# Optimization experiments

Measured on AMD Instinct MI355X. Metric: run time of the kernel, lower is better.

## Reference

```python
"""Hybrid decoder layer: sandwich-normalised parallel token mixers (chunked causal gMLP spatial gating, MoBA block-sparse attention with T5 relative bias, 4-head cross-attention into memory) merged by per-channel sigmoid gates, followed by a sandwich-normalised SwiGLU FFN.

Inputs: x (BATCH, SEQ, D_MODEL), mem (BATCH, MEM_LEN, D_MODEL), per-layer parameters stacked on a leading DEPTH axis, shared T5 bias table rel_bias (REL_BUCKETS, MOBA_HEADS).
Output: (BATCH, SEQ, D_MODEL).
"""
import math
import jax, jax.numpy as jnp
from jax import lax
import numpy as np

D_MODEL = 1024
BATCH = 16
SEQ = 2048
DEPTH = 1

MEM_LEN = 256
EPS = 1e-6
GMLP_GROUPS = 6
GMLP_GROUP_DIM = 128
GMLP_WIDTH = GMLP_GROUPS * GMLP_GROUP_DIM
CHUNK = 128
MOBA_HEADS = 12
HEAD_DIM = 64
MOBA_WIDTH = MOBA_HEADS * HEAD_DIM
MOBA_BLOCK = 256
MOBA_TOPK = 3
Q_CHUNK = 64
REL_BUCKETS = 32
REL_MAX_DIST = 128
MEM_HEADS = 4
MEM_HEAD_DIM = 128
MEM_WIDTH = MEM_HEADS * MEM_HEAD_DIM
N_BRANCHES = 3
D_FF = -(-8 * D_MODEL // (3 * 256)) * 256
IN_WIDTH = 2 * GMLP_WIDTH + 3 * MOBA_WIDTH + MEM_WIDTH + N_BRANCHES * D_MODEL
NEG = -1e30


def rms_norm(x, g):
    xf = x.astype(jnp.float32)
    y = xf * lax.rsqrt(jnp.mean(xf * xf, axis=-1, keepdims=True) + EPS)
    return (y * g.astype(jnp.float32)).astype(x.dtype)


def layer_norm(x, g, b):
    xf = x.astype(jnp.float32)
    mu = jnp.mean(xf, axis=-1, keepdims=True)
    xc = xf - mu
    y = xc * lax.rsqrt(jnp.mean(xc * xc, axis=-1, keepdims=True) + EPS)
    return (y * g.astype(jnp.float32) + b.astype(jnp.float32)).astype(x.dtype)


def t5_bucket(dist):
    max_exact = REL_BUCKETS // 2
    n = jnp.maximum(dist, 0)
    nf = jnp.maximum(n, 1).astype(jnp.float32)
    large = max_exact + (jnp.log(nf / max_exact) / math.log(REL_MAX_DIST / max_exact)
                         * (REL_BUCKETS - max_exact)).astype(jnp.int32)
    large = jnp.minimum(large, REL_BUCKETS - 1)
    return jnp.where(n < max_exact, n, large)


def gmlp_branch(u, v, ln_g, ln_b, w_s, b_s):
    B, S, _ = v.shape
    u = jax.nn.gelu(u)
    v = layer_norm(jax.nn.gelu(v), ln_g, ln_b)
    vc = v.reshape(B, S // CHUNK, CHUNK, GMLP_GROUPS, GMLP_GROUP_DIM)
    causal = jnp.tril(jnp.ones((CHUNK, CHUNK), dtype=bool))
    ws = jnp.where(causal[None], w_s, jnp.zeros_like(w_s))
    mixed = jnp.einsum('gts,bcsgd->bctgd', ws, vc) + b_s.T[None, None, :, :, None]
    return u * mixed.reshape(B, S, GMLP_WIDTH)


def moba_attention(q, k, v, rel_bias):
    B, H, S, d = q.shape
    n_blk = -(-S // MOBA_BLOCK)
    pad = n_blk * MOBA_BLOCK - S
    kp = jnp.pad(k, ((0, 0), (0, 0), (0, pad), (0, 0)))
    vp = jnp.pad(v, ((0, 0), (0, 0), (0, pad), (0, 0)))
    kb = kp.reshape(B, H, n_blk, MOBA_BLOCK, d)
    vb = vp.reshape(B, H, n_blk, MOBA_BLOCK, d)
    kmean = jnp.mean(kb.astype(jnp.float32), axis=3)
    gate = jnp.einsum('bhsd,bhnd->bhsn', q.astype(jnp.float32), kmean)
    cur = jnp.arange(S) // MOBA_BLOCK
    past = jnp.arange(n_blk)[None, :] < cur[:, None]
    gate = jnp.where(past[None, None], gate, NEG)
    k_sel = min(MOBA_TOPK, n_blk)
    _, idx = lax.top_k(gate, k_sel)

    n_qc = S // Q_CHUNK
    qs = q.reshape(B, H, n_qc, Q_CHUNK, d).transpose(0, 2, 1, 3, 4).reshape(B * n_qc, H, Q_CHUNK, d)
    ids = idx.reshape(B, H, n_qc, Q_CHUNK, k_sel).transpose(0, 2, 1, 3, 4).reshape(B * n_qc, H, Q_CHUNK, k_sel)
    bids = jnp.repeat(jnp.arange(B), n_qc)
    cids = jnp.tile(jnp.arange(n_qc), B)
    bias_h = rel_bias.T.astype(jnp.float32)
    h_ix = jnp.arange(H)
    blk_ar = jnp.arange(MOBA_BLOCK)

    def one_chunk(args):
        qc, ic, b, c = args
        kb_b = kb[b]
        vb_b = vb[b]
        t = c * Q_CHUNK + jnp.arange(Q_CHUNK)
        own = (c * Q_CHUNK) // MOBA_BLOCK
        k_g = kb_b[h_ix[:, None, None], ic]
        v_g = vb_b[h_ix[:, None, None], ic]
        key_pos = ic[..., None] * MOBA_BLOCK + blk_ar
        s_sel = jnp.einsum('hqd,hqknd->hqkn', qc, k_g).astype(jnp.float32)
        s_sel = s_sel + bias_h[h_ix[:, None, None, None], t5_bucket(t[None, :, None, None] - key_pos)]
        valid = ic < own
        s_sel = jnp.where(valid[..., None], s_sel, NEG)
        k_o = lax.dynamic_index_in_dim(kb_b, own, axis=1, keepdims=False)
        v_o = lax.dynamic_index_in_dim(vb_b, own, axis=1, keepdims=False)
        dist_o = t[:, None] - (own * MOBA_BLOCK + blk_ar)[None, :]
        s_own = jnp.einsum('hqd,hnd->hqn', qc, k_o).astype(jnp.float32) + bias_h[:, t5_bucket(dist_o)]
        s_own = jnp.where((dist_o >= 0)[None], s_own, NEG)
        logits = jnp.concatenate([s_sel.reshape(H, Q_CHUNK, k_sel * MOBA_BLOCK), s_own], axis=-1)
        p = jax.nn.softmax(logits, axis=-1)
        p_sel = p[..., :k_sel * MOBA_BLOCK].reshape(H, Q_CHUNK, k_sel, MOBA_BLOCK).astype(v.dtype)
        p_own = p[..., k_sel * MOBA_BLOCK:].astype(v.dtype)
        return jnp.einsum('hqkn,hqknd->hqd', p_sel, v_g) + jnp.einsum('hqn,hnd->hqd', p_own, v_o)

    out = lax.map(one_chunk, (qs, ids, bids, cids))
    return out.reshape(B, n_qc, H, Q_CHUNK, d).transpose(0, 2, 1, 3, 4).reshape(B, H, S, d)


def mem_attention(q, mem_n, w_kv):
    B, M, _ = mem_n.shape
    kv = mem_n @ w_kv
    k, v = jnp.split(kv, 2, axis=-1)
    k = k.reshape(B, M, MEM_HEADS, MEM_HEAD_DIM)
    v = v.reshape(B, M, MEM_HEADS, MEM_HEAD_DIM)
    s = jnp.einsum('bshd,bmhd->bhsm', q, k).astype(jnp.float32) * (MEM_HEAD_DIM ** -0.5)
    p = jax.nn.softmax(s, axis=-1).astype(v.dtype)
    return jnp.einsum('bhsm,bmhd->bshd', p, v)


def setup_inputs(seed: int = 0) -> dict:
    key = jax.random.key(seed)
    ks = jax.random.split(key, 24)
    f32 = jnp.float32

    def nrm(k, shape, scale):
        return jax.random.normal(k, shape, f32) * scale

    def gain(k, shape):
        return 1.0 + 0.05 * jax.random.normal(k, shape, f32)

    L, D = DEPTH, D_MODEL
    return {
        "x": nrm(ks[0], (BATCH, SEQ, D), 1.0),
        "mem": nrm(ks[1], (BATCH, MEM_LEN, D), 1.0),
        "ln_mix_pre": gain(ks[2], (L, D)),
        "ln_mix_post": gain(ks[3], (L, D)),
        "ln_ffn_pre": gain(ks[4], (L, D)),
        "ln_ffn_post": gain(ks[5], (L, D)),
        "ln_mem": gain(ks[6], (L, D)),
        "w_in": nrm(ks[7], (L, D, IN_WIDTH), D ** -0.5),
        "ln_v_gain": gain(ks[8], (L, GMLP_WIDTH)),
        "ln_v_bias": nrm(ks[9], (L, GMLP_WIDTH), 0.05),
        "w_spatial": nrm(ks[10], (L, GMLP_GROUPS, CHUNK, CHUNK), CHUNK ** -0.5),
        "b_spatial": 1.0 + nrm(ks[11], (L, GMLP_GROUPS, CHUNK), 0.1),
        "rel_bias": nrm(ks[12], (REL_BUCKETS, MOBA_HEADS), 0.5),
        "w_mem_kv": nrm(ks[13], (L, D, 2 * MEM_WIDTH), D ** -0.5),
        "w_branch_a": nrm(ks[14], (L, GMLP_WIDTH, D), GMLP_WIDTH ** -0.5),
        "w_branch_b": nrm(ks[15], (L, MOBA_WIDTH, D), MOBA_WIDTH ** -0.5),
        "w_branch_c": nrm(ks[16], (L, MEM_WIDTH, D), MEM_WIDTH ** -0.5),
        "w_out": nrm(ks[17], (L, D, D), D ** -0.5),
        "w_ffn_gate": nrm(ks[18], (L, D, D_FF), D ** -0.5),
        "w_ffn_up": nrm(ks[19], (L, D, D_FF), D ** -0.5),
        "w_ffn_down": nrm(ks[20], (L, D_FF, D), D_FF ** -0.5),
    }


def reference(x, mem, ln_mix_pre, ln_mix_post, ln_ffn_pre, ln_ffn_post, ln_mem, w_in,
              ln_v_gain, ln_v_bias, w_spatial, b_spatial, rel_bias, w_mem_kv,
              w_branch_a, w_branch_b, w_branch_c, w_out, w_ffn_gate, w_ffn_up, w_ffn_down):
    B, S, D = x.shape
    split_at = np.cumsum([GMLP_WIDTH, GMLP_WIDTH, MOBA_WIDTH, MOBA_WIDTH, MOBA_WIDTH, MEM_WIDTH]).tolist()
    for l in range(DEPTH):
        h = rms_norm(x, ln_mix_pre[l])
        proj = h @ w_in[l]
        a_u, a_v, b_q, b_k, b_v, c_q, g_logit = jnp.split(proj, split_at, axis=-1)
        a_out = gmlp_branch(a_u, a_v, ln_v_gain[l], ln_v_bias[l], w_spatial[l], b_spatial[l])
        to_heads = lambda t: t.reshape(B, S, MOBA_HEADS, HEAD_DIM).transpose(0, 2, 1, 3)
        b_att = moba_attention(to_heads(b_q) * (HEAD_DIM ** -0.5), to_heads(b_k), to_heads(b_v), rel_bias)
        b_out = b_att.transpose(0, 2, 1, 3).reshape(B, S, MOBA_WIDTH)
        mem_n = rms_norm(mem, ln_mem[l])
        c_out = mem_attention(c_q.reshape(B, S, MEM_HEADS, MEM_HEAD_DIM), mem_n, w_mem_kv[l]).reshape(B, S, MEM_WIDTH)
        gates = jax.nn.sigmoid(g_logit).reshape(B, S, N_BRANCHES, D)
        merged = (gates[:, :, 0] * (a_out @ w_branch_a[l])
                  + gates[:, :, 1] * (b_out @ w_branch_b[l])
                  + gates[:, :, 2] * (c_out @ w_branch_c[l]))
        x = x + rms_norm(merged @ w_out[l], ln_mix_post[l])
        h2 = rms_norm(x, ln_ffn_pre[l])
        f = (jax.nn.silu(h2 @ w_ffn_gate[l]) * (h2 @ w_ffn_up[l])) @ w_ffn_down[l]
        x = x + rms_norm(f, ln_ffn_post[l])
    return x
```

## Files before the change

kernel.hip:

```cpp
#include <hip/hip_runtime.h>
#include <hip/hip_cooperative_groups.h>
#include <cstdio>
#include <cstdint>
namespace cg = cooperative_groups;

typedef unsigned short bf16;
typedef unsigned v4u __attribute__((ext_vector_type(4)));
typedef float f32x4 __attribute__((ext_vector_type(4)));
#define LAS __attribute__((address_space(3)))
#define GAS __attribute__((address_space(1)))

constexpr int BATCH = 16, SEQ = 2048, DM = 1024, T = BATCH * SEQ;
constexpr int MEMLEN = 256, TM = BATCH * MEMLEN;
constexpr int CHUNK = 128;
constexpr int NH = 12, MBLK = 256, NBLK = SEQ / MBLK;
constexpr int MH = 4;
constexpr int DFF = 2816, INW = 7424;
constexpr float EPS = 1e-6f;
constexpr float LOG2E = 1.4426950408889634f;
constexpr float C2Q = 0.125f * LOG2E;
constexpr float C2M = 0.08838834764831845f * LOG2E;

constexpr size_t MiB = 1u << 20;
constexpr size_t DO_H = 0;
constexpr size_t DO_MEMN = 64 * MiB;
constexpr size_t DO_WCAT = 72 * MiB;
constexpr size_t DO_WOUT = 76 * MiB;
constexpr size_t DO_WGU = 78 * MiB;
constexpr size_t DO_WD = 89 * MiB;
constexpr size_t WS_CTL = 0;
constexpr size_t WS_KMEAN = 256 * 1024;
constexpr size_t WS_WIN = 1 * MiB;
constexpr size_t WS_WKV = 16 * MiB;
constexpr size_t WS_MEMKV = 18 * MiB;
constexpr size_t WS_MIX = 26 * MiB;
constexpr size_t WS_GV = 154 * MiB;
constexpr size_t WS_KB = 202 * MiB;
constexpr size_t WS_VB = 250 * MiB;
constexpr size_t WS_GATES = 298 * MiB;
constexpr size_t WS_Y = 26 * MiB;
constexpr size_t WS_HID = 26 * MiB;
constexpr size_t WS_F = 202 * MiB;
constexpr size_t WS_H2 = 320 * MiB;
constexpr size_t WS_X1 = 384 * MiB;
constexpr size_t WS_NEED = 512 * MiB;

__device__ __forceinline__ float bf2f(bf16 v) { return __uint_as_float((unsigned)v << 16); }
__device__ __forceinline__ unsigned f2bf(float f) { unsigned u = __float_as_uint(f); return (u + 0x7fffu + ((u >> 16) & 1u)) >> 16; }
__device__ __forceinline__ unsigned pk2(float lo, float hi) { return f2bf(lo) | (f2bf(hi) << 16); }
__device__ __forceinline__ float wave_sum(float v) {
#pragma unroll
    for (int o = 1; o < 64; o <<= 1) v += __shfl_xor(v, o);
    return v;
}
__device__ __forceinline__ float wave_max(float v) {
#pragma unroll
    for (int o = 1; o < 64; o <<= 1) v = fmaxf(v, __shfl_xor(v, o));
    return v;
}
__device__ __forceinline__ float fast_sigmoid(float x) { return __builtin_amdgcn_rcpf(1.0f + __builtin_amdgcn_exp2f(-LOG2E * x)); }
__device__ __forceinline__ float gelu_tanh(float x) {
    const float u = 0.7978845608028654f * (x + 0.044715f * x * x * x);
    return x * __builtin_amdgcn_rcpf(1.0f + __builtin_amdgcn_exp2f(-2.0f * LOG2E * u));
}
__device__ __forceinline__ int t5_bucket(int n) {
    if (n < 16) return n;
    int large = 16 + (int)(logf((float)n / 16.0f) / 2.0794415416798357f * 16.0f);
    return large < 31 ? large : 31;
}
namespace pg8 {
#define PG8_LAS __attribute__((address_space(3)))
typedef unsigned short bf16_t;
typedef short bf16x8 __attribute__((ext_vector_type(8)));
typedef float f32x4 __attribute__((ext_vector_type(4)));
typedef unsigned u32x4 __attribute__((ext_vector_type(4)));
constexpr int BM = 256, BK = 64, HALF = 128, HTB = HALF * BK * 2  , STAGE_BYTES = 8 * HTB, NXCD = 8, WGM = 8;

__host__ __device__ __forceinline__ int lds_byte(int r, int c) { const int st = (r >> 4) * 2 + (c >> 5), rr = r & 15, cc = c & 31, ob = rr * 64 + cc * 2; return st * 1024 + (ob ^ (((ob >> 9) & 1) << 5)); }
__host__ __device__ __forceinline__ void stage_rc(int b, int& R, int& C) { const int st = b / 1024, sb = b % 1024, swz = sb ^ (((sb >> 9) & 1) << 5); R = (st >> 1) * 16 + swz / 64; C = (st & 1) * 32 + (swz % 64) / 2; }
__host__ __device__ __forceinline__ int perm32(int rho) { const int n = rho >> 4, i = rho & 15; return 8 * (i >> 2) + 4 * n + (i & 3); }

struct Unit { int pm, pn; };
struct Gemm { const bf16_t* A; const bf16_t* Bt; int M, N, K; };

struct StaticOrder {
    int nM, nN, nwg, G, c;
    __host__ __device__ void init(int M, int N, int G_, int c_) { nM = M / BM; nN = N / BM; nwg = nM * nN; G = G_; c = c_; }
    __host__ __device__ bool next(int i, Unit& u) const {
        const long L = (long)i * G + c; if (L >= nwg) return false;
        int wgid = (int)L; { const int q = nwg / NXCD, r = nwg % NXCD, xcd = wgid % NXCD, off = wgid / NXCD; wgid = (xcd < r ? xcd * (q + 1) : r * (q + 1) + (xcd - r) * q) + off; }
        const int nig = WGM * nN, gid = wgid / nig, fm = gid * WGM, gsz = (nM - fm) < WGM ? (nM - fm) : WGM;
        u.pm = fm + ((wgid % nig) % gsz); u.pn = (wgid % nig) / gsz; return true;
    }
    __device__ __forceinline__ void a_ready(const Unit&) const {}
    __device__ __forceinline__ void done(const Unit&) const {}
};
#ifndef DBG_RAW
#define DBG_RAW 0
#endif
#ifndef DBG_NO_KMEAN
#define DBG_NO_KMEAN 0
#endif
typedef float f32x2_t __attribute__((ext_vector_type(2))); typedef __bf16 bf16x2_t __attribute__((ext_vector_type(2)));
__device__ __forceinline__ unsigned cvt_pk_bf16(float lo, float hi) { f32x2_t v = {lo, hi}; bf16x2_t b = __builtin_convertvector(v, bf16x2_t); return __builtin_bit_cast(unsigned, b); }

template <int ACT> __device__ __forceinline__ f32x4 act4(f32x4 v, float sc) {
    if (ACT == 0) return v * sc;
    f32x4 o;
#pragma unroll
    for (int j = 0; j < 4; ++j) o[j] = (ACT == 1) ? gelu_tanh(v[j]) : fast_sigmoid(v[j]);
    return o;
}
template <int ACT> __device__ __forceinline__ void store_tile_bf16(const f32x4 (&acc)[2][2][4][2], bf16_t* base, int ld, int row0, int col0, float sc) {
#pragma unroll
    for (int ai = 0; ai < 2; ++ai)
#pragma unroll
        for (int m = 0; m < 4; ++m) { bf16_t* rowp = base + (size_t)(row0 + ai * HALF + m * 16) * ld + col0;
#pragma unroll
            for (int bj = 0; bj < 2; ++bj) { const f32x4 v0 = act4<ACT>(acc[ai][bj][m][0], sc), v1 = act4<ACT>(acc[ai][bj][m][1], sc);
                u32x4 w; w.x = cvt_pk_bf16(v0[0], v0[1]); w.y = cvt_pk_bf16(v0[2], v0[3]); w.z = cvt_pk_bf16(v1[0], v1[1]); w.w = cvt_pk_bf16(v1[2], v1[3]);
                *(u32x4*)(rowp + bj * HALF) = w; } }
}
struct EpiProj {
    static constexpr bool PERM = true, AFTER_DRAIN = false;
    bf16_t *mix, *gv, *kb, *vb, *gates; float* kmean;
    __device__ __forceinline__ void operator()(const f32x4 (&acc)[2][2][4][2], const Unit& u, int wr, int wc, int fr, int fq) const {
        const int pn = u.pn, row0 = u.pm * BM + wr * 64 + fr, cw = wc * 32 + 8 * fq;
#if DBG_RAW
        if (pn < 3) store_tile_bf16<0>(acc, mix, 2048, row0, pn * 256 + cw, 1.f);
        else if (pn < 6) store_tile_bf16<0>(acc, gv, 768, row0, (pn - 3) * 256 + cw, 1.f);
        else if (pn < 9) store_tile_bf16<0>(acc, mix, 2048, row0, 768 + (pn - 6) * 256 + cw, 1.f);
#else
        if (pn < 3) store_tile_bf16<1>(acc, mix, 2048, row0, pn * 256 + cw, 1.f);
        else if (pn < 6) store_tile_bf16<1>(acc, gv, 768, row0, (pn - 3) * 256 + cw, 1.f);
        else if (pn < 9) store_tile_bf16<0>(acc, mix, 2048, row0, 768 + (pn - 6) * 256 + cw, C2Q);
#endif
        else if (pn < 12) {
            store_tile_bf16<0>(acc, kb, 768, row0, (pn - 9) * 256 + cw, 1.f);
#pragma unroll
            for (int bj = 0; bj < 2; ++bj)
#pragma unroll
                for (int n = 0; n < 2; ++n) { f32x4 s = (f32x4){0.f, 0.f, 0.f, 0.f};
#pragma unroll
                    for (int ai = 0; ai < 2; ++ai)
#pragma unroll
                        for (int m = 0; m < 4; ++m) s += acc[ai][bj][m][n];
#pragma unroll
                    for (int j = 0; j < 4; ++j) { float v = s[j]; v += __shfl_xor(v, 1); v += __shfl_xor(v, 2); v += __shfl_xor(v, 4); v += __shfl_xor(v, 8);
                        if (fr == 0 && !DBG_NO_KMEAN) atomicAdd(kmean + (size_t)u.pm * 768 + (pn - 9) * 256 + bj * HALF + cw + 4 * n + j, v * (1.0f / 256.0f)); } }
        }
        else if (pn < 15) store_tile_bf16<0>(acc, vb, 768, row0, (pn - 12) * 256 + cw, 1.f);
#if DBG_RAW
        else if (pn < 17) store_tile_bf16<0>(acc, mix, 2048, row0, 1536 + (pn - 15) * 256 + cw, 1.f);
        else store_tile_bf16<0>(acc, gates, 3072, row0, (pn - 17) * 256 + cw, 1.f);
#else
        else if (pn < 17) store_tile_bf16<0>(acc, mix, 2048, row0, 1536 + (pn - 15) * 256 + cw, C2M);
        else store_tile_bf16<2>(acc, gates, 3072, row0, (pn - 17) * 256 + cw, 1.f);
#endif
    }
};
struct EpiBf16Plain {
    static constexpr bool PERM = true, AFTER_DRAIN = false;
    bf16_t* O; int ld;
    __device__ __forceinline__ void operator()(const f32x4 (&acc)[2][2][4][2], const Unit& u, int wr, int wc, int fr, int fq) const {
        store_tile_bf16<0>(acc, O, ld, u.pm * BM + wr * 64 + fr, u.pn * BM + wc * 32 + 8 * fq, 1.f);
    }
};
struct EpiF32 {
    static constexpr bool PERM = false, AFTER_DRAIN = false;
    float* O; int ld;
    __device__ __forceinline__ void operator()(const f32x4 (&acc)[2][2][4][2], const Unit& u, int wr, int wc, int fr, int fq) const {
        const int row0 = u.pm * BM + wr * 64 + fr, col0 = u.pn * BM + wc * 32 + 4 * fq;
#pragma unroll
        for (int ai = 0; ai < 2; ++ai)
#pragma unroll
            for (int m = 0; m < 4; ++m) { float* rowp = O + (size_t)(row0 + ai * HALF + m * 16) * ld + col0;
#pragma unroll
                for (int bj = 0; bj < 2; ++bj)
#pragma unroll
                    for (int n = 0; n < 2; ++n) *(f32x4*)(rowp + bj * HALF + n * 16) = acc[ai][bj][m][n]; }
    }
};
struct EpiSwiGLU {
    static constexpr bool PERM = true, AFTER_DRAIN = false;
    bf16_t* O; int ld;
    __device__ __forceinline__ void operator()(const f32x4 (&acc)[2][2][4][2], const Unit& u, int wr, int wc, int fr, int fq) const {
        const int row0 = u.pm * BM + wr * 64 + fr, col0 = u.pn * HALF + wc * 32 + 8 * fq;
#pragma unroll
        for (int ai = 0; ai < 2; ++ai)
#pragma unroll
            for (int m = 0; m < 4; ++m) { f32x4 h[2];
#pragma unroll
                for (int n = 0; n < 2; ++n)
#pragma unroll
                    for (int j = 0; j < 4; ++j) { const float g = acc[ai][0][m][n][j]; h[n][j] = g * fast_sigmoid(g) * acc[ai][1][m][n][j]; }
                u32x4 w; w.x = cvt_pk_bf16(h[0][0], h[0][1]); w.y = cvt_pk_bf16(h[0][2], h[0][3]); w.z = cvt_pk_bf16(h[1][0], h[1][1]); w.w = cvt_pk_bf16(h[1][2], h[1][3]);
                *(u32x4*)(O + (size_t)(row0 + ai * HALF + m * 16) * ld + col0) = w; }
    }
};
struct EpiMerge {
    static constexpr bool PERM = true, AFTER_DRAIN = false;
    const bf16_t* gates; bf16_t* O;
    __device__ __forceinline__ bool want_mid(int t) const { return t == 12 || t == 24; }
    __device__ __forceinline__ void mid(f32x4 (&acc)[2][2][4][2], const Unit& u, int t, int wr, int wc, int fr, int fq) const {
        const int seg = (t == 12) ? 0 : 1;
        int row0 = u.pm * BM + wr * 64 + fr; asm volatile("" : "+v"(row0));
        const int col0 = u.pn * BM + wc * 32 + 8 * fq;
#pragma unroll
        for (int ai = 0; ai < 2; ++ai)
#pragma unroll
            for (int m = 0; m < 4; ++m) { const bf16_t* gp = gates + (size_t)(row0 + ai * HALF + m * 16) * 3072 + seg * 1024 + col0;
#pragma unroll
                for (int bj = 0; bj < 2; ++bj) { const u32x4 ga = *(const u32x4*)(gp + bj * HALF), gb = *(const u32x4*)(gp + 1024 + bj * HALF);
#pragma unroll
                    for (int e = 0; e < 8; ++e) { const unsigned wa = ga[e >> 1], wb = gb[e >> 1];
                        const float a = __uint_as_float((e & 1) ? (wa & 0xffff0000u) : (wa << 16)), b = __uint_as_float((e & 1) ? (wb & 0xffff0000u) : (wb << 16));
                        acc[ai][bj][m][e >> 2][e & 3] *= a * __builtin_amdgcn_rcpf(b); } } }
    }
    __device__ __forceinline__ void operator()(const f32x4 (&acc)[2][2][4][2], const Unit& u, int wr, int wc, int fr, int fq) const {
        int row0 = u.pm * BM + wr * 64 + fr; asm volatile("" : "+v"(row0));
        const int col0 = u.pn * BM + wc * 32 + 8 * fq;
#pragma unroll
        for (int ai = 0; ai < 2; ++ai)
#pragma unroll
            for (int m = 0; m < 4; ++m) { const size_t r = (size_t)(row0 + ai * HALF + m * 16);
#pragma unroll
                for (int bj = 0; bj < 2; ++bj) { const u32x4 ga = *(const u32x4*)(gates + r * 3072 + 2048 + col0 + bj * HALF); float o[8];
#pragma unroll
                    for (int e = 0; e < 8; ++e) { const unsigned wa = ga[e >> 1]; o[e] = acc[ai][bj][m][e >> 2][e & 3] * __uint_as_float((e & 1) ? (wa & 0xffff0000u) : (wa << 16)); }
                    u32x4 w; w.x = cvt_pk_bf16(o[0], o[1]); w.y = cvt_pk_bf16(o[2], o[3]); w.z = cvt_pk_bf16(o[4], o[5]); w.w = cvt_pk_bf16(o[6], o[7]);
                    *(u32x4*)(O + r * 1024 + col0 + bj * HALF) = w; } }
    }
};
template <class Epi, class Sched, bool ALIGN_EPI = false, bool SP2 = false, bool MID = false>
__device__ __forceinline__ void gemm_phase(PG8_LAS unsigned char* lds, const Gemm g, const Sched& S, const Epi& E, int wave_id) {
    int tid_ = wave_id * 64 + (int)__builtin_amdgcn_mbcnt_hi(~0u, __builtin_amdgcn_mbcnt_lo(~0u, 0u)); asm volatile("" : "+v"(tid_));
    const int tid = tid_, wid = __builtin_amdgcn_readfirstlane(tid >> 6), lane = tid & 63, wr = wid >> 2, wc = wid & 3, fr = lane & 15, fq = lane >> 4;
    const int K = g.K, nt = K / BK;
    unsigned voffA[2], voffB[2];
#pragma unroll
    for (int i = 0; i < 2; ++i) { int R, C; stage_rc(tid * 16 + i * 8192, R, C); const int Rb = Epi::PERM ? ((R & ~31) + perm32(R & 31)) : R;
        voffA[i] = (unsigned)(R * K + C) * 2u; voffB[i] = (unsigned)(Rb * K + C) * 2u; }
    const size_t kstep = (size_t)(BK * 2);
    const size_t hstep = (size_t)HALF * K * 2;
    const size_t tstep = 2 * hstep;
    const unsigned ldsw = (unsigned)wid * 1024u;
    const int aoff = lds_byte(wr * 64 + fr, fq * 8), boff = lds_byte(wc * 32 + fr, fq * 8);
#define PG8_SA(b, h) (((b) * 2 + (h)) * HTB)
#define PG8_SB(b, h) ((4 + (b) * 2 + (h)) * HTB)
#define PG8_STAGE(bufoff, gbase, voff) do { _Pragma("unroll") for (int _i = 0; _i < 2; ++_i) \
        __builtin_amdgcn_global_load_lds((const unsigned*)((const char*)(gbase) + (voff)[_i]), (PG8_LAS unsigned*)(lds + (bufoff) + ldsw + _i * 8192), 16, 0, 0); } while (0)
#define PG8_LDA(dst, b, h) do { _Pragma("unroll") for (int m = 0; m < 4; ++m) _Pragma("unroll") for (int k = 0; k < 2; ++k) dst[m][k] = *(const PG8_LAS bf16x8*)(lds + PG8_SA(b, h) + aoff + m * 2048 + k * 1024); } while (0)
#define PG8_LDB(dst, b, h) do { _Pragma("unroll") for (int n = 0; n < 2; ++n) _Pragma("unroll") for (int k = 0; k < 2; ++k) dst[n][k] = *(const PG8_LAS bf16x8*)(lds + PG8_SB(b, h) + boff + n * 2048 + k * 1024); } while (0)
#define PG8_MMA(ai, bj, At, Bt) do { __builtin_amdgcn_s_setprio(1); _Pragma("unroll") for (int m = 0; m < 4; ++m) _Pragma("unroll") for (int n = 0; n < 2; ++n) _Pragma("unroll") for (int k = 0; k < 2; ++k) \
        acc[ai][bj][m][n] = __builtin_amdgcn_mfma_f32_16x16x32_bf16(Bt[n][k], At[m][k], acc[ai][bj][m][n], 0, 0, 0); __builtin_amdgcn_s_setprio(0); } while (0)
#define PG8_WAIT_V(n) asm volatile("s_waitcnt vmcnt(" #n ")" ::: "memory")
#define PG8_WAIT_L(n) asm volatile("s_waitcnt lgkmcnt(" #n ")" ::: "memory")
#define PG8_BAR __builtin_amdgcn_s_barrier()
#define PG8_SCHED __builtin_amdgcn_sched_barrier(0)
    Unit cur, nxt; int ui = 0;
    if (!S.next(0, cur)) return;
    f32x4 acc[2][2][4][2];
#pragma unroll
    for (int a = 0; a < 2; ++a)
#pragma unroll
        for (int b = 0; b < 2; ++b)
#pragma unroll
            for (int m = 0; m < 4; ++m)
#pragma unroll
                for (int n = 0; n < 2; ++n) acc[a][b][m][n] = (f32x4){0.f, 0.f, 0.f, 0.f};
    bf16x8 At[4][2], B0[2][2], B1[2][2];
    const char* cA = (const char*)g.A + (size_t)cur.pm * tstep; const char* cB = (const char*)g.Bt + (size_t)cur.pn * tstep;
    S.a_ready(cur);
    if constexpr (SP2) {
        PG8_STAGE(PG8_SB(0, 0), cB, voffB); PG8_STAGE(PG8_SB(0, 1), cB + hstep, voffB); PG8_STAGE(PG8_SA(0, 0), cA, voffA); PG8_STAGE(PG8_SA(0, 1), cA + hstep, voffA);
        if (wr == 1) PG8_BAR;
        PG8_WAIT_V(2); PG8_BAR;
        PG8_STAGE(PG8_SB(1, 0), cB + kstep, voffB); PG8_STAGE(PG8_SA(1, 0), cA + kstep, voffA); PG8_STAGE(PG8_SB(1, 1), cB + hstep + kstep, voffB);
        PG8_WAIT_V(6); PG8_BAR;
    } else {
        PG8_STAGE(PG8_SB(0, 0), cB, voffB); PG8_STAGE(PG8_SA(0, 0), cA, voffA); PG8_STAGE(PG8_SB(0, 1), cB + hstep, voffB); PG8_STAGE(PG8_SA(0, 1), cA + hstep, voffA);
        if (wr == 1) PG8_BAR;
        PG8_WAIT_V(4); PG8_BAR;
        PG8_STAGE(PG8_SB(1, 0), cB + kstep, voffB); PG8_STAGE(PG8_SA(1, 0), cA + kstep, voffA); PG8_STAGE(PG8_SB(1, 1), cB + hstep + kstep, voffB);
        PG8_WAIT_V(6); PG8_BAR;
    }
    for (;;) {
        const bool has_next = S.next(ui + 1, nxt);
        const char* nA = has_next ? (const char*)g.A + (size_t)nxt.pm * tstep : cA; const char* nB = has_next ? (const char*)g.Bt + (size_t)nxt.pn * tstep : cB;
        for (int t = 0; t < nt; t += 2) {
            const bool last = (t == nt - 2);
            const char* a1 = cA + (size_t)(t + 1) * kstep;
            const char* a2 = last ? nA : cA + (size_t)(t + 2) * kstep; const char* b2 = last ? nB : cB + (size_t)(t + 2) * kstep;
            const char* a3 = a2 + kstep; const char* b3 = b2 + kstep;
            if (last && has_next) S.a_ready(nxt);
            if constexpr (SP2) {
            PG8_LDB(B0, 0, 0); PG8_LDB(B1, 0, 1); PG8_SCHED; PG8_LDA(At, 0, 0); PG8_STAGE(PG8_SA(1, 1), a1 + hstep, voffA);
            PG8_WAIT_V(8); PG8_WAIT_L(0); PG8_BAR; PG8_MMA(0, 0, At, B0); PG8_MMA(0, 1, At, B1); PG8_BAR; PG8_SCHED;
            PG8_LDA(At, 0, 1); PG8_STAGE(PG8_SB(0, 0), b2, voffB); PG8_STAGE(PG8_SB(0, 1), b2 + hstep, voffB); PG8_STAGE(PG8_SA(0, 0), a2, voffA);
            PG8_WAIT_V(8); PG8_WAIT_L(0); PG8_BAR; PG8_MMA(1, 0, At, B0); PG8_MMA(1, 1, At, B1); PG8_BAR; PG8_SCHED;
            PG8_LDB(B0, 1, 0); PG8_LDB(B1, 1, 1); PG8_SCHED; PG8_LDA(At, 1, 0); PG8_STAGE(PG8_SA(0, 1), a2 + hstep, voffA);
            PG8_WAIT_V(8); PG8_WAIT_L(0); PG8_BAR; PG8_MMA(0, 0, At, B0); PG8_MMA(0, 1, At, B1); PG8_BAR; PG8_SCHED;
            PG8_LDA(At, 1, 1); PG8_STAGE(PG8_SB(1, 0), b3, voffB); PG8_STAGE(PG8_SB(1, 1), b3 + hstep, voffB); PG8_STAGE(PG8_SA(1, 0), a3, voffA);
            PG8_WAIT_V(8); PG8_WAIT_L(0); PG8_BAR; PG8_MMA(1, 0, At, B0); PG8_MMA(1, 1, At, B1); PG8_BAR; PG8_SCHED;
            } else {
            PG8_LDB(B0, 0, 0); PG8_SCHED; PG8_LDA(At, 0, 0); PG8_STAGE(PG8_SA(1, 1), a1 + hstep, voffA);
            PG8_WAIT_L(8); PG8_BAR; PG8_WAIT_L(0); PG8_MMA(0, 0, At, B0); PG8_BAR; PG8_SCHED;
            PG8_LDB(B1, 0, 1); PG8_STAGE(PG8_SB(0, 0), b2, voffB);
            PG8_BAR; PG8_WAIT_L(0); PG8_MMA(0, 1, At, B1); PG8_BAR;
            PG8_LDA(At, 0, 1); PG8_STAGE(PG8_SA(0, 0), a2, voffA);
            PG8_BAR; PG8_WAIT_L(0); PG8_MMA(1, 0, At, B0); PG8_BAR; PG8_SCHED;
            PG8_STAGE(PG8_SB(0, 1), b2 + hstep, voffB);
            PG8_WAIT_V(6); PG8_BAR; PG8_MMA(1, 1, At, B1); PG8_BAR;
            PG8_LDB(B0, 1, 0); PG8_SCHED; PG8_LDA(At, 1, 0); PG8_STAGE(PG8_SA(0, 1), a2 + hstep, voffA);
            PG8_WAIT_L(8); PG8_BAR; PG8_WAIT_L(0); PG8_MMA(0, 0, At, B0); PG8_BAR; PG8_SCHED;
            PG8_LDB(B1, 1, 1); PG8_STAGE(PG8_SB(1, 0), b3, voffB);
            PG8_BAR; PG8_WAIT_L(0); PG8_MMA(0, 1, At, B1); PG8_BAR;
            PG8_LDA(At, 1, 1); PG8_STAGE(PG8_SA(1, 0), a3, voffA);
            PG8_BAR; PG8_WAIT_L(0); PG8_MMA(1, 0, At, B0); PG8_BAR; PG8_SCHED;
            PG8_STAGE(PG8_SB(1, 1), b3 + hstep, voffB);
            PG8_WAIT_V(6); PG8_BAR; PG8_MMA(1, 1, At, B1); PG8_BAR;
            }
            if constexpr (MID) { if (E.want_mid(t + 2)) E.mid(acc, cur, t + 2, wr, wc, fr, fq); }
        }
        if constexpr (ALIGN_EPI) { if (wr == 0) PG8_BAR; }
        if constexpr (!Epi::AFTER_DRAIN) { E(acc, cur, wr, wc, fr, fq); S.done(cur); }
        if (!has_next) break;
#pragma unroll
        for (int a = 0; a < 2; ++a)
#pragma unroll
            for (int b = 0; b < 2; ++b)
#pragma unroll
                for (int m = 0; m < 4; ++m)
#pragma unroll
                    for (int n = 0; n < 2; ++n) acc[a][b][m][n] = (f32x4){0.f, 0.f, 0.f, 0.f};
        cur = nxt; cA = nA; cB = nB; ++ui;
        if constexpr (ALIGN_EPI) { if (wr == 1) PG8_BAR; }
    }
    PG8_WAIT_V(0);
    if constexpr (!ALIGN_EPI) { if (wr == 0) PG8_BAR; }
    PG8_BAR;
    if constexpr (Epi::AFTER_DRAIN) { E.fused(acc, cur, wr, wc, fr, fq, lds, wid, lane); S.done(cur); }
#undef PG8_SA
#undef PG8_SB
#undef PG8_STAGE
#undef PG8_LDA
#undef PG8_LDB
#undef PG8_MMA
#undef PG8_WAIT_V
#undef PG8_WAIT_L
#undef PG8_BAR
#undef PG8_SCHED
}
}
#include <hip/hip_bf16.h>
#include <cmath>
namespace mattn {
using bf16=__hip_bfloat16;
using bf16x8=__attribute__((ext_vector_type(8)))short;
using s16x4=__attribute__((ext_vector_type(4)))short;
using f32x16=__attribute__((ext_vector_type(16)))float;
using u32x4=__attribute__((ext_vector_type(4)))unsigned;
typedef float f32x4_t __attribute__((ext_vector_type(4)));
constexpr int SEQ=2048,D=64,QP=2048,KP=768,QCOL=768,NHEADS=12;
constexpr int NW=8,QBLK=32,QB=QBLK*NW,KVBLK=64,NQB=SEQ/QB;
__device__ __forceinline__ int crow(int r,int hi){return (r&3)+8*(r>>2)+4*hi;}
#define SBAR() __builtin_amdgcn_sched_barrier(0)
constexpr int NSLOT=3, SLOTB=8192;
constexpr int LDS_K=0, LDS_V=NSLOT*SLOTB, LDS_WS=2*NSLOT*SLOTB, LDS_OST=LDS_WS+NW*64*4, LDS_TAB=LDS_OST+NW*4096, LDS_BYTES=LDS_TAB+2048;
constexpr float C2=0.125f*1.4426950408889634f;
__device__ __forceinline__ void glds16(const void*gsrc,unsigned lds_dst){unsigned keep;
  asm volatile("s_mov_b32 %0, m0\n\ts_mov_b32 m0, %2\n\ts_nop 0\n\tglobal_load_lds_dwordx4 %1, off\n\ts_mov_b32 m0, %0":"=&s"(keep):"v"(gsrc),"s"(lds_dst):"memory");}
__device__ __forceinline__ float max3f(float a,float b,float c){float r;asm("v_max3_f32 %0, %1, %2, %3":"=v"(r):"v"(a),"v"(b),"v"(c));return r;}
__device__ __forceinline__ float max2f(float a,float b){float r;asm("v_max_f32_e32 %0, %1, %2":"=v"(r):"v"(a),"v"(b));return r;}
__device__ __forceinline__ float fadd_s(float a,float b){float r;asm("v_add_f32_e32 %0, %1, %2":"=v"(r):"v"(a),"v"(b));return r;}
__device__ __forceinline__ float fsub_s(float a,float b){float r;asm("v_sub_f32_e32 %0, %1, %2":"=v"(r):"v"(a),"v"(b));return r;}
typedef float f32x2_t __attribute__((ext_vector_type(2))); typedef __bf16 bf16x2_t __attribute__((ext_vector_type(2)));
__device__ __forceinline__ unsigned cvtpk_s(float lo,float hi){f32x2_t v={lo,hi};bf16x2_t b=__builtin_convertvector(v,bf16x2_t);return __builtin_bit_cast(unsigned,b);}
#define WAIT_BAR(N) asm volatile("s_waitcnt vmcnt(" #N ") lgkmcnt(0)\n\ts_barrier":::"memory")

__device__ __forceinline__ void qkt(f32x16&p0,f32x16&p1,const char*Kslot,const bf16x8*qr,const f32x16&negm,int r32,int hi){
  const char*kb=Kslot+hi*1024+r32*16;
  #pragma unroll
  for(int d0=0;d0<4;++d0){
    const bf16x8 b0=*reinterpret_cast<const bf16x8*>(kb+d0*2048);
    const bf16x8 b1=*reinterpret_cast<const bf16x8*>(kb+d0*2048+512);
    if(d0==0){p0=__builtin_amdgcn_mfma_f32_32x32x16_bf16(b0,qr[0],negm,0,0,0);p1=__builtin_amdgcn_mfma_f32_32x32x16_bf16(b1,qr[0],negm,0,0,0);}
    else{p0=__builtin_amdgcn_mfma_f32_32x32x16_bf16(b0,qr[d0],p0,0,0,0);p1=__builtin_amdgcn_mfma_f32_32x32x16_bf16(b1,qr[d0],p1,0,0,0);}}
}
typedef __attribute__((address_space(3))) const char* lds_cptr;
typedef short v4i16_t __attribute__((ext_vector_type(4)));
__device__ __forceinline__ void kload8(bf16x8*kf,lds_cptr kp){
  kf[0]=*(const __attribute__((address_space(3))) bf16x8*)(kp);      kf[1]=*(const __attribute__((address_space(3))) bf16x8*)(kp+512);
  kf[2]=*(const __attribute__((address_space(3))) bf16x8*)(kp+2048); kf[3]=*(const __attribute__((address_space(3))) bf16x8*)(kp+2560);
  kf[4]=*(const __attribute__((address_space(3))) bf16x8*)(kp+4096); kf[5]=*(const __attribute__((address_space(3))) bf16x8*)(kp+4608);
  kf[6]=*(const __attribute__((address_space(3))) bf16x8*)(kp+6144); kf[7]=*(const __attribute__((address_space(3))) bf16x8*)(kp+6656);
}
__device__ __forceinline__ void kload2(bf16x8*kf,lds_cptr kp,int j){ kf[2*j]=*(const __attribute__((address_space(3))) bf16x8*)(kp+j*2048); kf[2*j+1]=*(const __attribute__((address_space(3))) bf16x8*)(kp+j*2048+512); }
__device__ __forceinline__ s16x4 vtr(lds_cptr p){ return __builtin_bit_cast(s16x4,__builtin_amdgcn_ds_read_tr16_b64_v4i16((__attribute__((address_space(3))) v4i16_t*)p)); }
__device__ __forceinline__ float rowmax(const f32x16&p0,const f32x16&p1){
  float a=max3f(p0[0],p0[1],p1[0]),b=max3f(p0[2],p0[3],p1[1]);a=max3f(a,p1[2],p1[3]);
  #pragma unroll
  for(int r=4;r<16;r+=4){a=max3f(a,p0[r],p0[r+1]);b=max3f(b,p0[r+2],p0[r+3]);a=max3f(a,p1[r],p1[r+1]);b=max3f(b,p1[r+2],p1[r+3]);}
  const float m=max2f(a,b);
  auto rr=__builtin_amdgcn_permlane32_swap(__float_as_uint(m),__float_as_uint(m),false,false);
  return max2f(__uint_as_float(rr[0]),__uint_as_float(rr[1]));
}
__device__ __forceinline__ void pv(f32x16*o,int vb,bf16x8 pa0,bf16x8 pa1,bf16x8 pa2,bf16x8 pa3){
  #pragma unroll
  for(int d0=0;d0<2;++d0){s16x4 lo[4],hi[4];
    #pragma unroll
    for(int ks=0;ks<4;++ks){
      asm volatile("ds_read_b64_tr_b16 %0,%1 offset:%c2":"=&v"(lo[ks]):"v"(vb),"i"(d0*4096+ks*1024):"memory");
      asm volatile("ds_read_b64_tr_b16 %0,%1 offset:%c2":"=&v"(hi[ks]):"v"(vb),"i"(d0*4096+ks*1024+512):"memory");}
    asm volatile("s_waitcnt lgkmcnt(0)":::"memory");SBAR();
    #define PK(k) (bf16x8){lo[k][0],lo[k][1],lo[k][2],lo[k][3],hi[k][0],hi[k][1],hi[k][2],hi[k][3]}
    o[d0]=__builtin_amdgcn_mfma_f32_32x32x16_bf16(pa0,PK(0),o[d0],0,0,0);
    o[d0]=__builtin_amdgcn_mfma_f32_32x32x16_bf16(pa1,PK(1),o[d0],0,0,0);
    o[d0]=__builtin_amdgcn_mfma_f32_32x32x16_bf16(pa2,PK(2),o[d0],0,0,0);
    o[d0]=__builtin_amdgcn_mfma_f32_32x32x16_bf16(pa3,PK(3),o[d0],0,0,0);
    #undef PK
  }
}

#ifndef ATTN_STORE16
#define ATTN_STORE16(p,v) (*(u32x4*)(p)=(v))
#endif
template<int THRL> __device__ __forceinline__ void attn_unit(int b,int h,int qb,const bf16*Q,const bf16*__restrict__ K,const bf16*__restrict__ V,bf16*O,const float*__restrict__ kmean,const float*__restrict__ relb,char*shm){
  const int tid=threadIdx.x,lane=tid&63,r32=lane&31,hi=lane>>5; const int wid=__builtin_amdgcn_readfirstlane(tid>>6);
  const long rowbase=(long)b*SEQ; const int q0=qb*QB;
  const bf16*Qw=Q+(rowbase+q0+wid*QBLK)*QP+QCOL+h*D;
  const bf16*Kh=K+rowbase*KP+h*D,*Vh=V+rowbase*KP+h*D;
  const unsigned lds0=(unsigned)(uintptr_t)shm;
  float*wsf=(float*)(shm+LDS_WS)+wid*64;
  float*tabR=(float*)(shm+LDS_TAB);
  { const int j_=tid, dist_=383-j_; float v_=-INFINITY; if(dist_>=0){ const int dd_=dist_<128?dist_:128; v_=relb[t5_bucket(dd_)*NHEADS+h]*1.4426950408889634f; } tabR[j_]=v_; }
  const float b31=relb[31*NHEADS+h]*1.4426950408889634f;
  const int qw0=q0+wid*QBLK;
  const bf16*ksrc=Kh+(long)lane*KP+wid*8;
  const bf16*vsrc=Vh+(long)(16*(wid&3)+(lane>>2))*KP+(wid>>2)*32+(lane&3)*8;
  const unsigned kdst=lds0+LDS_K+wid*1024, vdst=lds0+LDS_V+wid*1024;
  #define DMA_K(t,slot) glds16(ksrc+(long)(t)*KVBLK*KP,(unsigned)__builtin_amdgcn_readfirstlane(kdst+(slot)))
  #define DMA_V(t,slot) glds16(vsrc+(long)(t)*KVBLK*KP,(unsigned)__builtin_amdgcn_readfirstlane(vdst+(slot)))
  const int vb0=(int)(lds0+LDS_V)+((lane>>4)&1)*32+(lane&3)*8+(4*hi+((lane&15)>>2))*64;
  const char*Kbase=shm+LDS_K; bf16x8 kf[8];
  const lds_cptr shm3=(lds_cptr)shm; const lds_cptr kp0=shm3+LDS_K+hi*1024+r32*16; const lds_cptr vp0=shm3+LDS_V+((lane>>4)&1)*32+(lane&3)*8+(4*hi+((lane&15)>>2))*64;
  const int NT=(q0+QB)/KVBLK;
  DMA_K(0,0);DMA_V(0,0);DMA_K(1,SLOTB);
  bf16x8 qr[4];
  #pragma unroll
  for(int d0=0;d0<4;++d0)qr[d0]=*reinterpret_cast<const bf16x8*>(&Qw[(long)r32*QP+d0*16+hi*8]);
  unsigned sel=0u;
  if(qb>0){ float gt[7];
    _Pragma("unroll") for(int n=0;n<7;++n){ float a_=0.f; if(n<qb){ const float*km=kmean+n*768+8*hi;
        _Pragma("unroll") for(int d0=0;d0<4;++d0){ const f32x4_t k0=*(const f32x4_t*)(km+16*d0), k1=*(const f32x4_t*)(km+16*d0+4);
          _Pragma("unroll") for(int j=0;j<4;++j){ a_+=__uint_as_float(((unsigned)(unsigned short)qr[d0][j])<<16)*k0[j]; a_+=__uint_as_float(((unsigned)(unsigned short)qr[d0][j+4])<<16)*k1[j]; } }
        a_+=__shfl_xor(a_,32); } gt[n]=a_; }
    _Pragma("unroll") for(int n=0;n<7;++n) if(n<qb){ int rank=0;
      _Pragma("unroll") for(int m=0;m<7;++m) if(m!=n&&m<qb) rank+=(gt[m]>gt[n]||(gt[m]==gt[n]&&m<n))?1:0;
      if(rank<3) sel|=1u<<n; } }
  float mhat=0.f,l_reg=0.f;f32x16 o[2];o[0]=f32x16{};o[1]=f32x16{};f32x16 cin;
  const int qabs=qw0+r32; bool near_=false;
  #define TILE_SETUP(t) do{ const int k0_=64*(t); const bool above_=k0_>qw0+31, far_=(qw0-k0_-63)>=128; \
    const bool lsel_=((t)>=4*qb)||(((sel>>((t)>>2))&1u)!=0u); \
    const float c0_=(above_||!lsel_)?-INFINITY:((far_?b31:0.f)-mhat); \
    _Pragma("unroll") for(int r=0;r<16;++r)cin[r]=c0_; asm volatile("":"+v"(cin)); near_=!above_&&!far_; }while(0)
  #define NEARADD(P0,P1,t) do{ if(near_){ const float*tp_=tabR+(383-(qabs-64*(t)-4*hi)); \
    _Pragma("unroll") for(int r=0;r<16;++r){ P0[r]+=tp_[(r&3)+8*(r>>2)]; P1[r]+=tp_[(r&3)+8*(r>>2)+32]; } } }while(0)
  bool resc=false;
  #define START(P0,P1) do{ const float rm=rowmax(P0,P1); resc=false; \
    { const float dl=(rm==-INFINITY)?0.f:rm; mhat=fadd_s(mhat,dl);     \
      _Pragma("unroll") for(int r=0;r<16;++r){P0[r]=fsub_s(P0[r],dl);P1[r]=fsub_s(P1[r],dl);} } \
    _Pragma("unroll") for(int r=0;r<16;++r)P0[r]=__builtin_amdgcn_exp2f(P0[r]); }while(0)
  #define RESC() do{ if(resc){ asm volatile("s_waitcnt lgkmcnt(0)":::"memory"); \
      _Pragma("unroll") for(int d_=0;d_<2;++d_) _Pragma("unroll") for(int r=0;r<16;++r)o[d_][r]*=wsf[crow(r,hi)]; } }while(0)
  f32x16 pA0,pA1,pB0,pB1;
  int sl_prev=0,sl_cur=0,sl_next=SLOTB;
  #define ROT() do{sl_prev=sl_cur;sl_cur=sl_next;sl_next=(sl_next==(NSLOT-1)*SLOTB)?0:sl_next+SLOTB;}while(0)
  DMA_K(2,2*SLOTB);
  WAIT_BAR(3);
  TILE_SETUP(0); qkt(pA0,pA1,Kbase,qr,cin,r32,hi);asm volatile("s_nop 15\n\ts_nop 7":"+v"(pA0),"+v"(pA1));NEARADD(pA0,pA1,0);asm volatile("s_nop 1":"+v"(pA0),"+v"(pA1));
  START(pA0,pA1);
  _Pragma("unroll") for(int r=0;r<16;++r)pA1[r]=__builtin_amdgcn_exp2f(pA1[r]);
  WAIT_BAR(0);
  DMA_K(3,0);DMA_V(1,SLOTB);
  ROT();
  kload8(kf,kp0+sl_cur);
  WAIT_BAR(2);
  s16x4 vlo[8],vhi[8]; u32x4 pw0,pw1,pw2,pw3;
  #define PKW(P,B) cvtpk_s(P[B],P[B+1])
  #define PAF(k) __builtin_bit_cast(bf16x8,pw##k)
  #define VFR(i) (bf16x8){vlo[i][0],vlo[i][1],vlo[i][2],vlo[i][3],vhi[i][0],vhi[i][1],vhi[i][2],vhi[i][3]}
  #define PIN(x) asm volatile("":"+v"(x))
  #define MX3(a,b,c) __builtin_fmaxf(__builtin_fmaxf((a),(b)),(c))
  #define GAPA(MF,A0,A1,A2,A3,W0,W1,PW) do{ MF; sacc+=A0; sacc+=A1; sacc+=A2; sacc+=A3; PIN(sacc); W0; W1; PIN(PW); SBAR(); }while(0)
  #define EX(v) __builtin_amdgcn_exp2f(v)
  #define GAPB(MF,X,B) do{ MF; X[B]=EX(X[B]); X[B+1]=EX(X[B+1]); X[B+2]=EX(X[B+2]); X[B+3]=EX(X[B+3]); PIN(X); SBAR(); }while(0)
  #define VRD(i) do{ vlo[i]=vtr(vp_+(((i)>>2)*4096+((i)&3)*1024)); vhi[i]=vtr(vp_+(((i)>>2)*4096+((i)&3)*1024+512)); }while(0)
  #define KRD(G,j) do{ if(G){ kload2(kf,kp0+sl_next,j); SBAR(); } }while(0)
  #define STEP(C0,C1,P0,P1,t,GK,GV,GL) do{ TILE_SETUP(t); SBAR(); \
    const lds_cptr vp_=vp0+sl_prev; \
    VRD(0); SBAR(); float sacc=(P0[0]+P0[1]); \
    GAPA(C0=__builtin_amdgcn_mfma_f32_32x32x16_bf16(kf[0],qr[0],cin,0,0,0), P0[2],P0[3],P0[4],P0[5],     pw0[0]=PKW(P0,0), pw0[1]=PKW(P0,2), pw0); \
    VRD(4); SBAR(); GAPA(C1=__builtin_amdgcn_mfma_f32_32x32x16_bf16(kf[1],qr[0],cin,0,0,0), P0[6],P0[7],P0[8],P0[9],     pw0[2]=PKW(P0,4), pw0[3]=PKW(P0,6), pw0); \
    VRD(1); SBAR(); GAPA(C0=__builtin_amdgcn_mfma_f32_32x32x16_bf16(kf[2],qr[1],C0,0,0,0),   P0[10],P0[11],P0[12],P0[13], pw1[0]=PKW(P0,8), pw1[1]=PKW(P0,10), pw1); \
    VRD(5); SBAR(); GAPA(C1=__builtin_amdgcn_mfma_f32_32x32x16_bf16(kf[3],qr[1],C1,0,0,0),   P0[14],P0[15],P1[0],P1[1],   pw1[2]=PKW(P0,12),pw1[3]=PKW(P0,14), pw1); \
    VRD(2); SBAR(); GAPA(C0=__builtin_amdgcn_mfma_f32_32x32x16_bf16(kf[4],qr[2],C0,0,0,0),   P1[2],P1[3],P1[4],P1[5],     pw2[0]=PKW(P1,0), pw2[1]=PKW(P1,2), pw2); \
    VRD(6); SBAR(); GAPA(C1=__builtin_amdgcn_mfma_f32_32x32x16_bf16(kf[5],qr[2],C1,0,0,0),   P1[6],P1[7],P1[8],P1[9],     pw2[2]=PKW(P1,4), pw2[3]=PKW(P1,6), pw2); \
    VRD(3); SBAR(); GAPA(C0=__builtin_amdgcn_mfma_f32_32x32x16_bf16(kf[6],qr[3],C0,0,0,0),   P1[10],P1[11],P1[12],P1[13], pw3[0]=PKW(P1,8), pw3[1]=PKW(P1,10), pw3); \
    VRD(7); SBAR(); GAPA(C1=__builtin_amdgcn_mfma_f32_32x32x16_bf16(kf[7],qr[3],C1,0,0,0),   P1[14],P1[15],0.f,0.f,       pw3[2]=PKW(P1,12),pw3[3]=PKW(P1,14), pw3); \
    l_reg+=sacc; \
    if(GK){DMA_K((t)+3,sl_cur);} if(GV){DMA_V((t)+1,sl_next);} \
    NEARADD(C0,C1,t); \
    { float a=MX3(C0[0],C0[1],C1[0]),b=MX3(C0[2],C0[3],C1[1]); a=MX3(a,C1[2],C1[3]); \
      _Pragma("unroll") for(int r=4;r<16;r+=4){a=MX3(a,C0[r],C0[r+1]);b=MX3(b,C0[r+2],C0[r+3]);a=MX3(a,C1[r],C1[r+1]);b=MX3(b,C1[r+2],C1[r+3]);} \
      float rm=__builtin_fmaxf(a,b); { auto rr=__builtin_amdgcn_permlane32_swap(__float_as_uint(rm),__float_as_uint(rm),false,false); rm=__builtin_fmaxf(__uint_as_float(rr[0]),__uint_as_float(rr[1])); } \
      resc=false; \
      if(__builtin_expect(__any(rm>(float)THRL),0)){ const float dl=__builtin_fmaxf(rm,0.f); mhat+=dl; \
        _Pragma("unroll") for(int r=0;r<16;++r){C0[r]-=dl;C1[r]-=dl;} \
        const float f=__builtin_amdgcn_exp2f(-dl); l_reg*=f; if(hi==0)wsf[r32]=f; resc=true; } } \
    SBAR(); \
    GAPB(o[0]=__builtin_amdgcn_mfma_f32_32x32x16_bf16(PAF(0),VFR(0),o[0],0,0,0), C0,0); \
    GAPB(o[1]=__builtin_amdgcn_mfma_f32_32x32x16_bf16(PAF(0),VFR(4),o[1],0,0,0), C0,4); \
    KRD(GL,0); GAPB(o[0]=__builtin_amdgcn_mfma_f32_32x32x16_bf16(PAF(1),VFR(1),o[0],0,0,0), C0,8); \
    KRD(GL,1); GAPB(o[1]=__builtin_amdgcn_mfma_f32_32x32x16_bf16(PAF(1),VFR(5),o[1],0,0,0), C0,12); \
    KRD(GL,2); GAPB(o[0]=__builtin_amdgcn_mfma_f32_32x32x16_bf16(PAF(2),VFR(2),o[0],0,0,0), C1,0); \
    KRD(GL,3); GAPB(o[1]=__builtin_amdgcn_mfma_f32_32x32x16_bf16(PAF(2),VFR(6),o[1],0,0,0), C1,4); \
    GAPB(o[0]=__builtin_amdgcn_mfma_f32_32x32x16_bf16(PAF(3),VFR(3),o[0],0,0,0), C1,8); \
    GAPB(o[1]=__builtin_amdgcn_mfma_f32_32x32x16_bf16(PAF(3),VFR(7),o[1],0,0,0), C1,12); \
    }while(0)
  int t=1;
  for(;t+7<NT;t+=2){
    STEP(pB0,pB1,pA0,pA1,t,true,true,true);     WAIT_BAR(2); RESC(); ROT();
    STEP(pA0,pA1,pB0,pB1,t+1,true,true,true);   WAIT_BAR(2); RESC(); ROT();
  }
  #define ENDW(tt) do{ if((tt)+3<NT){WAIT_BAR(2);} else if((tt)+2<NT){WAIT_BAR(1);} else {WAIT_BAR(0);} }while(0)
  for(;t+1<NT;t+=2){
    STEP(pB0,pB1,pA0,pA1,t,(t+3<NT),(t+1<NT),(t+1<NT));       ENDW(t);   RESC(); ROT();
    STEP(pA0,pA1,pB0,pB1,t+1,(t+4<NT),(t+2<NT),(t+2<NT));     ENDW(t+1); RESC(); ROT();
  }
  STEP(pB0,pB1,pA0,pA1,NT-1,false,false,false); RESC();
  { float sacc=pB0[0]+pB0[1]; _Pragma("unroll") for(int r=2;r<16;++r)sacc+=pB0[r]; _Pragma("unroll") for(int r=0;r<16;++r)sacc+=pB1[r]; l_reg+=sacc;
    pw0=(u32x4){PKW(pB0,0),PKW(pB0,2),PKW(pB0,4),PKW(pB0,6)};pw1=(u32x4){PKW(pB0,8),PKW(pB0,10),PKW(pB0,12),PKW(pB0,14)};pw2=(u32x4){PKW(pB1,0),PKW(pB1,2),PKW(pB1,4),PKW(pB1,6)};pw3=(u32x4){PKW(pB1,8),PKW(pB1,10),PKW(pB1,12),PKW(pB1,14)};
    SBAR(); pv(o,vb0+sl_cur,PAF(0),PAF(1),PAF(2),PAF(3)); }
  #undef PKW
  #undef PAF
  #undef VFR
  #undef PIN
  #undef MX3
  #undef GAPA
  #undef GAPB
  #undef EX
  #undef VRD
  #undef KRD
  #undef STEP
  #undef ENDW
  {auto rr=__builtin_amdgcn_permlane32_swap(__float_as_uint(l_reg),__float_as_uint(l_reg),false,false);l_reg=__uint_as_float(rr[0])+__uint_as_float(rr[1]);}
  if(hi==0)wsf[32+r32]=l_reg;asm volatile("s_waitcnt lgkmcnt(0)":::"memory");
  float rli[16];
  #pragma unroll
  for(int r=0;r<16;++r)rli[r]=__builtin_amdgcn_rcpf(wsf[32+crow(r,hi)]);
  bf16*Ow=O+(rowbase+q0+wid*QBLK)*QP+QCOL+h*D;
  { bf16*stg=(bf16*)(shm+LDS_OST)+wid*2048;
    #pragma unroll
    for(int r=0;r<16;++r){const int orow=crow(r,hi);
      #pragma unroll
      for(int d0=0;d0<2;++d0)stg[orow*64+d0*32+r32]=__float2bfloat16(o[d0][r]*rli[r]);}
    asm volatile("s_waitcnt lgkmcnt(0)":::"memory");
    #pragma unroll
    for(int i=0;i<4;++i){const int row=i*8+(lane>>3),ch=lane&7; const u32x4 v=*(const u32x4*)(stg+row*64+ch*8); ATTN_STORE16(Ow+(long)row*QP+ch*8,v);} }
  asm volatile("s_waitcnt lgkmcnt(0)\n\ts_barrier":::"memory");
  #undef DMA_K
  #undef DMA_V
  #undef TILE_SETUP
  #undef NEARADD
  #undef START
  #undef RESC
  #undef ROT
}
constexpr int ATTN_LDS_BYTES=LDS_BYTES;
struct AttnTensors { const bf16* Q; const bf16* K; const bf16* V; bf16* O; const float* kmean; const float* relb; };
template<int THRL=8> __device__ __forceinline__ void attn_phase(char*lds,const AttnTensors&T,int vcu,int G){
  for(int p=vcu*3;p<768;p+=G*3){
    for(int i=0;i<3&&p+i<768;++i){ const int pr=p+i, bh=pr>>2, s=pr&3, b=bh/NHEADS, h=bh-b*NHEADS; const float*km=T.kmean+(long)b*8*768+h*64;
      attn_unit<THRL>(b,h,s,T.Q,T.K,T.V,T.O,km,T.relb,lds);
      attn_unit<THRL>(b,h,7-s,T.Q,T.K,T.V,T.O,km,T.relb,lds); } }
}
#undef SBAR
#undef WAIT_BAR
}
namespace mix2 {
typedef short bf16x8 __attribute__((ext_vector_type(8)));
typedef short s16x4 __attribute__((ext_vector_type(4)));
typedef float f32x16 __attribute__((ext_vector_type(16)));
typedef float f32x4v __attribute__((ext_vector_type(4)));
typedef unsigned u32x4 __attribute__((ext_vector_type(4)));
typedef unsigned u32x2 __attribute__((ext_vector_type(2)));
typedef __attribute__((address_space(3))) unsigned char* ldsp;
typedef __attribute__((address_space(3))) const unsigned char* ldscp;
__device__ __forceinline__ int crow(int r, int hi) { return (r & 3) + 8 * (r >> 2) + 4 * hi; }
__device__ __forceinline__ s16x4 vtr(ldscp p) { return __builtin_bit_cast(s16x4, __builtin_amdgcn_ds_read_tr16_b64_v4i16((__attribute__((address_space(3))) s16x4*)p)); }
__device__ __forceinline__ unsigned cvt2(float lo, float hi) { typedef float f2 __attribute__((ext_vector_type(2))); typedef __bf16 b2 __attribute__((ext_vector_type(2))); f2 v = {lo, hi}; b2 b = __builtin_convertvector(v, b2); return __builtin_bit_cast(unsigned, b); }
__device__ __forceinline__ float bflo(unsigned w) { return __uint_as_float(w << 16); }
__device__ __forceinline__ float bfhi(unsigned w) { return __uint_as_float(w & 0xffff0000u); }
#define MFMA32(a, b, c) __builtin_amdgcn_mfma_f32_32x32x16_bf16(a, b, c, 0, 0, 0)

constexpr int G_VN = 1024, G_W = 1024 + 32768;
__device__ __forceinline__ void gmlp_phase(ldsp lds, int wave, int vcu, int G, const bf16* gv, const float* gain, const float* bias, const float* wsp, const float* bsp, bf16* mix) {
    const int lane = (int)__builtin_amdgcn_mbcnt_hi(~0u, __builtin_amdgcn_mbcnt_lo(~0u, 0u)), tid = wave * 64 + lane, r32 = lane & 31, hi = lane >> 5;
    __attribute__((address_space(3))) float* stats = (__attribute__((address_space(3))) float*)lds;
    for (int chunk = vcu; chunk < T / CHUNK; chunk += G) {
        const int base = chunk * CHUNK;
        for (int rr = 0; rr < 16; ++rr) { const int row = wave * 16 + rr;
            const unsigned long long* gp = (const unsigned long long*)(gv + (size_t)(base + row) * 768) + lane;
            float v[12]; float s = 0.f;
#pragma unroll
            for (int j = 0; j < 3; ++j) { const unsigned long long w = gp[64 * j]; const unsigned lo = (unsigned)w, hw = (unsigned)(w >> 32);
                v[4 * j] = bflo(lo); v[4 * j + 1] = bfhi(lo); v[4 * j + 2] = bflo(hw); v[4 * j + 3] = bfhi(hw); s += (v[4 * j] + v[4 * j + 1]) + (v[4 * j + 2] + v[4 * j + 3]); }
            const float mu = wave_sum(s) * (1.f / 768.f); float q = 0.f;
#pragma unroll
            for (int j = 0; j < 12; ++j) { const float d = v[j] - mu; q += d * d; }
            const float rstd = rsqrtf(wave_sum(q) * (1.f / 768.f) + EPS);
            if (lane == 0) { stats[2 * row] = mu; stats[2 * row + 1] = rstd; } }
        __syncthreads();
        for (int g = 0; g < 6; ++g) {
#pragma unroll
            for (int k = 0; k < 4; ++k) { const int id = tid + 512 * k, s = id >> 4, c = id & 15, ch = g * 128 + c * 8;
                const u32x4 w = *(const u32x4*)(gv + (size_t)(base + s) * 768 + ch);
                const f32x4v g0 = *(const f32x4v*)(gain + ch), g1 = *(const f32x4v*)(gain + ch + 4), b0 = *(const f32x4v*)(bias + ch), b1 = *(const f32x4v*)(bias + ch + 4);
                const float mu = stats[2 * s], rs = stats[2 * s + 1];
                u32x4 o;
                o.x = cvt2((bflo(w.x) - mu) * rs * g0[0] + b0[0], (bfhi(w.x) - mu) * rs * g0[1] + b0[1]);
                o.y = cvt2((bflo(w.y) - mu) * rs * g0[2] + b0[2], (bfhi(w.y) - mu) * rs * g0[3] + b0[3]);
                o.z = cvt2((bflo(w.z) - mu) * rs * g1[0] + b1[0], (bfhi(w.z) - mu) * rs * g1[1] + b1[1]);
                o.w = cvt2((bflo(w.w) - mu) * rs * g1[2] + b1[2], (bfhi(w.w) - mu) * rs * g1[3] + b1[3]);
                *(__attribute__((address_space(3))) u32x4*)(lds + G_VN + (c >> 2) * 8192 + s * 64 + (c & 3) * 16) = o;
                const int t = s;
                const f32x4v w0 = *(const f32x4v*)(wsp + (size_t)g * 16384 + t * 128 + c * 8), w1 = *(const f32x4v*)(wsp + (size_t)g * 16384 + t * 128 + c * 8 + 4);
                float wv[8] = {w0[0], w0[1], w0[2], w0[3], w1[0], w1[1], w1[2], w1[3]};
#pragma unroll
                for (int j = 0; j < 8; ++j) if (c * 8 + j > t) wv[j] = 0.f;
                u32x4 ow; ow.x = cvt2(wv[0], wv[1]); ow.y = cvt2(wv[2], wv[3]); ow.z = cvt2(wv[4], wv[5]); ow.w = cvt2(wv[6], wv[7]);
                *(__attribute__((address_space(3))) u32x4*)(lds + G_W + t * 256 + ((c ^ (t & 15)) << 4)) = ow; }
            __syncthreads();
            const int tb = wave & 3, dh = wave >> 2;
            f32x16 acc0 = {}, acc1 = {};
            const int trow = 32 * tb + r32;
            ldscp vb = (ldscp)(lds + G_VN + (2 * dh) * 8192 + (8 * hi + ((lane & 15) >> 2)) * 64 + ((lane >> 4) & 1) * 32 + (lane & 3) * 8);
            for (int ks = 0; ks <= 2 * tb + 1; ++ks) {
                const bf16x8 a = *(__attribute__((address_space(3))) const bf16x8*)(lds + G_W + trow * 256 + (((2 * ks + hi) ^ (trow & 15)) << 4));
                const s16x4 l0 = vtr(vb + ks * 1024), h0 = vtr(vb + ks * 1024 + 256), l1 = vtr(vb + 8192 + ks * 1024), h1 = vtr(vb + 8192 + ks * 1024 + 256);
                const bf16x8 v0 = {l0[0], l0[1], l0[2], l0[3], h0[0], h0[1], h0[2], h0[3]}, v1 = {l1[0], l1[1], l1[2], l1[3], h1[0], h1[1], h1[2], h1[3]};
                acc0 = MFMA32(a, v0, acc0); acc1 = MFMA32(a, v1, acc1);
            }
#pragma unroll
            for (int r = 0; r < 16; ++r) { const int tl = 32 * tb + crow(r, hi); const float bs = bsp[g * CHUNK + tl];
                bf16* mp = mix + (size_t)(base + tl) * 2048 + g * 128 + dh * 64 + r32;
                mp[0] = (bf16)f2bf(bf2f(mp[0]) * (acc0[r] + bs)); mp[32] = (bf16)f2bf(bf2f(mp[32]) * (acc1[r] + bs)); }
            __syncthreads();
        }
    }
}

constexpr int M_V = 65536, M_WS = 131072, M_LDS = 131072 + 2048;
__device__ __forceinline__ void memattn_phase(ldsp lds, int wave, int vcu, int G, bf16* mix, const bf16* memkv) {
    const int lane = (int)__builtin_amdgcn_mbcnt_hi(~0u, __builtin_amdgcn_mbcnt_lo(~0u, 0u)), tid = wave * 64 + lane, r32 = lane & 31, hi = lane >> 5;
    __attribute__((address_space(3))) float* wsf = (__attribute__((address_space(3))) float*)(lds + M_WS) + wave * 64;
    for (int task = vcu; task < BATCH * MH * 4; task += G) {
        const int bh = task >> 2, jq = task & 3, b = bh >> 2, h = bh & 3;
#pragma unroll
        for (int k = 0; k < 8; ++k) { const int id = tid + 512 * k, row = id >> 4, c = id & 15;
            const bf16* src = memkv + (size_t)(b * MEMLEN + row) * 1024 + h * 128 + c * 8;
            const u32x4 kk = *(const u32x4*)src, vv = *(const u32x4*)(src + 512);
            *(__attribute__((address_space(3))) u32x4*)(lds + row * 256 + ((c ^ (row & 15)) << 4)) = kk;
            *(__attribute__((address_space(3))) u32x4*)(lds + M_V + (c >> 2) * 16384 + row * 64 + (c & 3) * 16) = vv; }
        __syncthreads();
        for (int qi = 0; qi < 2; ++qi) {
            const int t0 = b * SEQ + (2 * jq + qi) * 256 + wave * 32;
            bf16x8 qr[8];
#pragma unroll
            for (int d0 = 0; d0 < 8; ++d0) qr[d0] = *(const bf16x8*)(mix + (size_t)(t0 + r32) * 2048 + 1536 + h * 128 + d0 * 16 + hi * 8);
            f32x16 o[4]; o[0] = f32x16{}; o[1] = f32x16{}; o[2] = f32x16{}; o[3] = f32x16{};
            float mrow = -INFINITY, lsum = 0.f;
            ldscp vb = (ldscp)(lds + M_V + (4 * hi + ((lane & 15) >> 2)) * 64 + ((lane >> 4) & 1) * 32 + (lane & 3) * 8);
            for (int kc = 0; kc < 4; ++kc) {
                f32x16 p0 = {}, p1 = {};
                const int krow = kc * 64 + r32;
#pragma unroll
                for (int d0 = 0; d0 < 8; ++d0) { const int sw = ((2 * d0 + hi) ^ (r32 & 15)) << 4;
                    const bf16x8 k0 = *(__attribute__((address_space(3))) const bf16x8*)(lds + krow * 256 + sw), k1 = *(__attribute__((address_space(3))) const bf16x8*)(lds + (krow + 32) * 256 + sw);
                    p0 = MFMA32(k0, qr[d0], p0); p1 = MFMA32(k1, qr[d0], p1); }
                float mx = fmaxf(p0[0], p1[0]);
#pragma unroll
                for (int r = 1; r < 16; ++r) mx = fmaxf(mx, fmaxf(p0[r], p1[r]));
                mx = fmaxf(mx, __shfl_xor(mx, 32));
                const float mn = fmaxf(mrow, mx), alpha = __builtin_amdgcn_exp2f(mrow - mn); mrow = mn;
                float ps = 0.f;
#pragma unroll
                for (int r = 0; r < 16; ++r) { p0[r] = __builtin_amdgcn_exp2f(p0[r] - mn); p1[r] = __builtin_amdgcn_exp2f(p1[r] - mn); ps += p0[r] + p1[r]; }
                lsum = lsum * alpha + ps;
                if (hi == 0) wsf[r32] = alpha;
                u32x4 pw0, pw1, pw2, pw3;
                pw0 = (u32x4){cvt2(p0[0], p0[1]), cvt2(p0[2], p0[3]), cvt2(p0[4], p0[5]), cvt2(p0[6], p0[7])};
                pw1 = (u32x4){cvt2(p0[8], p0[9]), cvt2(p0[10], p0[11]), cvt2(p0[12], p0[13]), cvt2(p0[14], p0[15])};
                pw2 = (u32x4){cvt2(p1[0], p1[1]), cvt2(p1[2], p1[3]), cvt2(p1[4], p1[5]), cvt2(p1[6], p1[7])};
                pw3 = (u32x4){cvt2(p1[8], p1[9]), cvt2(p1[10], p1[11]), cvt2(p1[12], p1[13]), cvt2(p1[14], p1[15])};
                if (kc > 0) {
#pragma unroll
                    for (int r = 0; r < 16; ++r) { const float f = wsf[crow(r, hi)];
#pragma unroll
                        for (int dq = 0; dq < 4; ++dq) o[dq][r] *= f; } }
#pragma unroll
                for (int dq = 0; dq < 4; ++dq) {
#pragma unroll
                    for (int ks = 0; ks < 4; ++ks) { ldscp vp = vb + dq * 16384 + (kc * 64 + ks * 16) * 64;
                        const s16x4 l = vtr(vp), hh = vtr(vp + 512);
                        const bf16x8 vf = {l[0], l[1], l[2], l[3], hh[0], hh[1], hh[2], hh[3]};
                        const u32x4 pa = ks == 0 ? pw0 : (ks == 1 ? pw1 : (ks == 2 ? pw2 : pw3));
                        o[dq] = MFMA32(__builtin_bit_cast(bf16x8, pa), vf, o[dq]); } }
            }
            lsum += __shfl_xor(lsum, 32);
            if (hi == 0) wsf[32 + r32] = 1.0f / lsum;
#pragma unroll
            for (int r = 0; r < 16; ++r) { const float f = wsf[32 + crow(r, hi)];
                bf16* op = mix + (size_t)(t0 + crow(r, hi)) * 2048 + 1536 + h * 128 + r32;
#pragma unroll
                for (int dq = 0; dq < 4; ++dq) op[dq * 32] = (bf16)f2bf(o[dq][r] * f); }
        }
        __syncthreads();
    }
}
#undef MFMA32
}
typedef GAS unsigned gu32;
#define RLX_AGENT __ATOMIC_RELAXED, __HIP_MEMORY_SCOPE_AGENT
#define XB_TMO      128
#define XB_XCNT(j)  (256  + 64 * (j))
#define XB_XSUB(j)  (1280 + 64 * (j))
#define XB_XGEN(j)  (2304 + 64 * (j))
#define XB_TOP      3328
#define XB_TOPGEN   3392
#define XCD_BAR_WORDS 3456
#define XB_SPIN_CAP (1u << 18)

__device__ __forceinline__ unsigned xb_ld(unsigned* p)              { return __hip_atomic_load(p, __ATOMIC_RELAXED, __HIP_MEMORY_SCOPE_AGENT); }
__device__ __forceinline__ unsigned xb_add(unsigned* p, unsigned v) { return __hip_atomic_fetch_add(p, v, __ATOMIC_RELAXED, __HIP_MEMORY_SCOPE_AGENT); }
__device__ __forceinline__ unsigned xb_xcc_id() { return (unsigned)__builtin_amdgcn_s_getreg((3 << 11) | 20) & 0xFu; }
#define XB_SPIN(cond, bar) do { unsigned _sp = 0; while (cond) { __builtin_amdgcn_s_sleep(1); \
    if ((++_sp & 255u) == 0u) { if (xb_ld(&(bar)[XB_TMO])) break; if (_sp > XB_SPIN_CAP) { atomicAdd(&(bar)[XB_TMO], 1u); break; } } } } while (0)

struct XcdBarrier {
    unsigned* bar; unsigned x;
    volatile LAS unsigned* st;
};

__device__ __forceinline__ int xb_lane() { return (int)__builtin_amdgcn_mbcnt_hi(~0u, __builtin_amdgcn_mbcnt_lo(~0u, 0u)); }
__device__ __forceinline__ XcdBarrier xcd_barrier_post(unsigned* bar, volatile LAS unsigned* st, int wave_id) {
    XcdBarrier b; b.bar = bar; b.x = xb_xcc_id(); b.st = st;
    if (wave_id == 0 && xb_lane() == 0) (void)xb_add(&bar[XB_XCNT(b.x)], 1u);
    return b;
}
__device__ __forceinline__ void xcd_barrier_complete(unsigned* bar, unsigned x, unsigned& nloc, unsigned& nx) {
    const unsigned G = gridDim.x * gridDim.y * gridDim.z;
    unsigned sum, cnt, mine, sp = 0u;
    for (;;) {
        sum = 0u; cnt = 0u; mine = 0u;
#pragma unroll
        for (unsigned j = 0; j < 16; ++j) { const unsigned c = xb_ld(&bar[XB_XCNT(j)]); sum += c; cnt += (c > 0u) ? 1u : 0u; mine = (j == x) ? c : mine; }
        if (sum == G) break;
        __builtin_amdgcn_s_sleep(1);
        if ((++sp & 255u) == 0u) { if (xb_ld(&bar[XB_TMO])) break; if (sp > XB_SPIN_CAP) { atomicAdd(&bar[XB_TMO], 1u); break; } }
    }
    nloc = mine > 0u ? mine : 1u; nx = cnt > 0u ? cnt : 1u;
}

__device__ __forceinline__ void xcd_barrier(const XcdBarrier& b, int wave_id) {
    asm volatile("s_waitcnt vmcnt(0)" ::: "memory");
    __syncthreads();
    if (wave_id == 0 && xb_lane() == 0) {
        unsigned* bar = b.bar;
        __builtin_amdgcn_s_waitcnt(0);
        unsigned nloc = b.st[0], nx = b.st[1];
        if (nloc == 0u) { xcd_barrier_complete(bar, b.x, nloc, nx); b.st[0] = nloc; b.st[1] = nx; }
        const unsigned old = xb_add(&bar[XB_XSUB(b.x)], 1u);
        const unsigned gen = old / nloc;
        if (old + 1u == (gen + 1u) * nloc) {
            __builtin_amdgcn_fence(__ATOMIC_RELEASE, "agent");
            asm volatile("s_waitcnt vmcnt(0)" ::: "memory");
            const unsigned og = xb_add(&bar[XB_TOP], 1u);
            const unsigned tg = og / nx;
            if (og + 1u == (tg + 1u) * nx) xb_add(&bar[XB_TOPGEN], 1u);
            else XB_SPIN(xb_ld(&bar[XB_TOPGEN]) == tg, bar);
            __builtin_amdgcn_fence(__ATOMIC_ACQUIRE, "agent");
            xb_add(&bar[XB_XGEN(b.x)], 1u);
            asm volatile("s_waitcnt vmcnt(0)" ::: "memory");
        } else {
            XB_SPIN(xb_ld(&bar[XB_XGEN(b.x)]) == gen, bar);
            __builtin_amdgcn_fence(__ATOMIC_ACQUIRE, "agent");
            asm volatile("s_waitcnt vmcnt(0)" ::: "memory");
        }
    }
    __syncthreads();
}
#ifndef DBG_NAIVE_GMLP
#define DBG_NAIVE_GMLP 0
#endif
#ifndef DBG_NAIVE_MEMATTN
#define DBG_NAIVE_MEMATTN 0
#endif
#ifndef DBG_NAIVE_MOBA
#define DBG_NAIVE_MOBA 0
#endif
#ifndef DBG_P1
#define DBG_P1 3
#endif
constexpr int NWAVES = 8;
constexpr int RING_BYTES = 131072;
constexpr int LDS_BYTES = 147456;

struct Args { const float* in[21]; float* out; unsigned char* ws; int ph_lo, ph_hi; };

__device__ __forceinline__ int opq(int v) { asm volatile("" : "+v"(v)); return v; }
__device__ __forceinline__ int lane_id() { return (int)__builtin_amdgcn_mbcnt_hi(~0u, __builtin_amdgcn_mbcnt_lo(~0u, 0u)); }
struct Frame {
    LAS unsigned char* lds;
    int wave, vcu, G;
};

__device__ __forceinline__ void p0_transpose_item(const float* W, int K, int N, bf16* WT, int ldt, int col_off, int mode, LAS float* scr, int item, int lane) {
    const int nblk = N / 32, kb = item / nblk, nb = item % nblk, k0 = 64 * kb, n0 = 32 * nb;
#pragma unroll 8
    for (int i = 0; i < 32; ++i) { const int kk = 2 * i + (lane >> 5); scr[kk * 33 + (lane & 31)] = W[(size_t)(k0 + kk) * N + n0 + (lane & 31)]; }
    asm volatile("s_waitcnt lgkmcnt(0)" ::: "memory");
    const int c = lane & 7;
    const int rbase = mode ? ((n0 / 128) * 256 + (n0 % 128) + (mode == 2 ? 128 : 0)) : n0;
#pragma unroll
    for (int j = 0; j < 4; ++j) { const int n = (lane >> 3) + 8 * j; const LAS float* s = scr + (8 * c) * 33 + n;
        v4u o; o.x = pk2(s[0 * 33], s[1 * 33]); o.y = pk2(s[2 * 33], s[3 * 33]); o.z = pk2(s[4 * 33], s[5 * 33]); o.w = pk2(s[6 * 33], s[7 * 33]);
        *(v4u*)(WT + (size_t)(rbase + n) * ldt + col_off + k0 + 8 * c) = o; }
    asm volatile("s_waitcnt lgkmcnt(0)" ::: "memory");
}
__device__ __forceinline__ void rms_row_bf16(const float* xrow, const float* g, bf16* orow, int lane_) {
    const int lane = opq(lane_);
    const f32x4* xr = (const f32x4*)xrow + lane;
    f32x4 v[4]; float s = 0.f;
#pragma unroll
    for (int j = 0; j < 4; ++j) { v[j] = xr[64 * j]; s += (v[j].x * v[j].x + v[j].y * v[j].y) + (v[j].z * v[j].z + v[j].w * v[j].w); }
    const float r = rsqrtf(wave_sum(s) * (1.f / DM) + EPS);
    unsigned long long* o8 = (unsigned long long*)orow + lane;
#pragma unroll
    for (int j = 0; j < 4; ++j) { const f32x4 gg = ((const f32x4*)g)[lane + 64 * j];
        o8[64 * j] = (unsigned long long)pk2(v[j].x * r * gg.x, v[j].y * r * gg.y) | ((unsigned long long)pk2(v[j].z * r * gg.z, v[j].w * r * gg.w) << 32); }
}
__device__ __forceinline__ void post_norm_row(const float* xin, const float* y, const float* g1, float* x1out, const float* g2, bf16* h2, int lane_) {
    const int lane = opq(lane_);
    const f32x4* yr = (const f32x4*)y + lane; const f32x4* xr = (const f32x4*)xin + lane;
    f32x4 v[4]; float s = 0.f;
#pragma unroll
    for (int j = 0; j < 4; ++j) { v[j] = yr[64 * j]; s += (v[j].x * v[j].x + v[j].y * v[j].y) + (v[j].z * v[j].z + v[j].w * v[j].w); }
    const float r = rsqrtf(wave_sum(s) * (1.f / DM) + EPS);
    float s2 = 0.f;
#pragma unroll
    for (int j = 0; j < 4; ++j) { const f32x4 gg = ((const f32x4*)g1)[lane + 64 * j]; const f32x4 xx = xr[64 * j];
        v[j] = xx + v[j] * r * gg; ((f32x4*)x1out)[lane + 64 * j] = v[j];
        s2 += (v[j].x * v[j].x + v[j].y * v[j].y) + (v[j].z * v[j].z + v[j].w * v[j].w); }
    if (h2) {
        const float r2 = rsqrtf(wave_sum(s2) * (1.f / DM) + EPS);
        unsigned long long* o8 = (unsigned long long*)h2 + lane;
#pragma unroll
        for (int j = 0; j < 4; ++j) { const f32x4 gg = ((const f32x4*)g2)[lane + 64 * j];
            o8[64 * j] = (unsigned long long)pk2(v[j].x * r2 * gg.x, v[j].y * r2 * gg.y) | ((unsigned long long)pk2(v[j].z * r2 * gg.z, v[j].w * r2 * gg.w) << 32); }
    }
}

__device__ __forceinline__ void gmlp_body(Frame& F, const bf16* gv, const float* gain, const float* bias, const float* wsp, const float* bsp, bf16* mix) {
    LAS float* stats = (LAS float*)F.lds;
    LAS float* vn = (LAS float*)(F.lds + 1024);
    LAS float* wl = (LAS float*)(F.lds + 1024 + 65536);
    const int lane = opq(lane_id()), tid = F.wave * 64 + lane;
    for (int chunk = F.vcu; chunk < T / CHUNK; chunk += F.G) {
        const int base = chunk * CHUNK;
        for (int r = F.wave; r < CHUNK; r += NWAVES) {
            float v[12]; float s = 0.f;
#pragma unroll
            for (int j = 0; j < 12; ++j) { v[j] = bf2f(gv[(size_t)(base + r) * 768 + lane + 64 * j]); s += v[j]; }
            const float mu = wave_sum(s) * (1.f / 768.f); float q = 0.f;
#pragma unroll
            for (int j = 0; j < 12; ++j) { const float d = v[j] - mu; q += d * d; }
            const float rstd = rsqrtf(wave_sum(q) * (1.f / 768.f) + EPS);
            if (lane == 0) { stats[2 * r] = mu; stats[2 * r + 1] = rstd; }
        }
        __syncthreads();
        for (int g = 0; g < 6; ++g) {
            for (int i = tid; i < CHUNK * 128; i += NWAVES * 64) { const int s = i >> 7, d = i & 127, ch = g * 128 + d;
                vn[i] = (bf2f(gv[(size_t)(base + s) * 768 + ch]) - stats[2 * s]) * stats[2 * s + 1] * gain[ch] + bias[ch];
                wl[i] = wsp[(size_t)g * CHUNK * CHUNK + i]; }
            __syncthreads();
            const int d = tid & 127, tq = tid >> 7;
            for (int i = 0; i < 32; ++i) { const int tl = tq + 4 * i; float a = 0.f;
                for (int s = 0; s <= tl; ++s) a += wl[tl * 128 + s] * vn[s * 128 + d];
                a += bsp[g * CHUNK + tl];
                const size_t o = (size_t)(base + tl) * 2048 + g * 128 + d;
                mix[o] = (bf16)f2bf(bf2f(mix[o]) * a); }
            __syncthreads();
        }
    }
}
__device__ __forceinline__ void moba_body(Frame& F, bf16* mix, const bf16* kb, const bf16* vb, const float* kmean, const float* relb) {
    LAS float* lg = (LAS float*)F.lds + F.wave * 1024;
    const int lane = opq(lane_id());
    for (int w = F.vcu * NWAVES + F.wave; w < BATCH * NH * SEQ; w += F.G * NWAVES) {
        const int s = w % SEQ, bh = w / SEQ, h = bh % NH, b = bh / NH;
        const int t = b * SEQ + s, cur = s / MBLK;
        float q[64];
#pragma unroll
        for (int d = 0; d < 64; ++d) q[d] = bf2f(mix[(size_t)t * 2048 + 768 + h * 64 + d]);
        float gt[8];
#pragma unroll
        for (int n = 0; n < 8; ++n) { float a = 0.f;
            if (n < cur) { const float* km = kmean + (size_t)(b * NBLK + n) * 768 + h * 64;
#pragma unroll
                for (int d = 0; d < 64; ++d) a += q[d] * km[d]; }
            gt[n] = a; }
        unsigned sel = 0;
#pragma unroll
        for (int n = 0; n < 8; ++n) if (n < cur) { int rank = 0;
#pragma unroll
            for (int m = 0; m < 8; ++m) if (m < cur && m != n) rank += (gt[m] > gt[n] || (gt[m] == gt[n] && m < n)) ? 1 : 0;
            if (rank < 3) sel |= 1u << n; }
        int nslot = 0; float mx = -INFINITY;
        for (int n = 0; n <= cur; ++n) {
            if (n < cur && !((sel >> n) & 1u)) continue;
#pragma unroll
            for (int i = 0; i < 4; ++i) { const int j = lane + 64 * i, kp = n * MBLK + j, dist = s - kp; float l = -INFINITY;
                if (dist >= 0) { const bf16* kr = kb + (size_t)(b * SEQ + kp) * 768 + h * 64; float a = 0.f;
#pragma unroll
                    for (int d = 0; d < 64; ++d) a += q[d] * bf2f(kr[d]);
                    l = a + relb[t5_bucket(dist) * NH + h] * LOG2E; }
                lg[nslot * 256 + j] = l; mx = fmaxf(mx, l); }
            ++nslot;
        }
        mx = wave_max(mx);
        float sum = 0.f; const int nk = nslot * 256;
        for (int j = lane; j < nk; j += 64) { const float p = exp2f(lg[j] - mx); lg[j] = p; sum += p; }
        sum = wave_sum(sum);
        asm volatile("s_waitcnt lgkmcnt(0)" ::: "memory");
        float o = 0.f; int slot = 0;
        for (int n = 0; n <= cur; ++n) {
            if (n < cur && !((sel >> n) & 1u)) continue;
            const int jmax = (n == cur) ? (s - cur * MBLK + 1) : MBLK;
            for (int j = 0; j < jmax; ++j) o += lg[slot * 256 + j] * bf2f(vb[(size_t)(b * SEQ + n * MBLK + j) * 768 + h * 64 + lane]);
            ++slot;
        }
        mix[(size_t)t * 2048 + 768 + h * 64 + lane] = (bf16)f2bf(o / sum);
        asm volatile("s_waitcnt lgkmcnt(0)" ::: "memory");
    }
}
__device__ __forceinline__ void memattn_body(Frame& F, bf16* mix, const bf16* memkv) {
    LAS float* lg = (LAS float*)(F.lds + 32768) + F.wave * 256;
    const int lane = opq(lane_id());
    for (int w = F.vcu * NWAVES + F.wave; w < BATCH * MH * SEQ; w += F.G * NWAVES) {
        const int s = w % SEQ, bh = w / SEQ, h = bh % MH, b = bh / MH;
        const int t = b * SEQ + s;
        float mx = -INFINITY;
#pragma unroll
        for (int i = 0; i < 4; ++i) { const int m = lane + 64 * i;
            const bf16* kr = memkv + (size_t)(b * MEMLEN + m) * 1024 + h * 128; float a = 0.f;
            for (int d = 0; d < 128; ++d) a += bf2f(mix[(size_t)t * 2048 + 1536 + h * 128 + d]) * bf2f(kr[d]);
            lg[m] = a; mx = fmaxf(mx, a); }
        mx = wave_max(mx);
        float sum = 0.f;
#pragma unroll
        for (int i = 0; i < 4; ++i) { const int m = lane + 64 * i; const float p = exp2f(lg[m] - mx); lg[m] = p; sum += p; }
        sum = wave_sum(sum);
        asm volatile("s_waitcnt lgkmcnt(0)" ::: "memory");
        float o0 = 0.f, o1 = 0.f;
        for (int m = 0; m < MEMLEN; ++m) { const bf16* vr = memkv + (size_t)(b * MEMLEN + m) * 1024 + 512 + h * 128;
            const float p = lg[m]; o0 += p * bf2f(vr[lane]); o1 += p * bf2f(vr[lane + 64]); }
        mix[(size_t)t * 2048 + 1536 + h * 128 + lane] = (bf16)f2bf(o0 / sum);
        mix[(size_t)t * 2048 + 1536 + h * 128 + lane + 64] = (bf16)f2bf(o1 / sum);
        asm volatile("s_waitcnt lgkmcnt(0)" ::: "memory");
    }
}

__global__ void __launch_bounds__(NWAVES * 64, 2) mega_fwd(Args args) {
    extern __shared__ __attribute__((aligned(16))) unsigned char lds_raw[];
    cg::grid_group grid = cg::this_grid();
    Frame F;
    F.lds = (LAS unsigned char*)lds_raw;
    F.wave = __builtin_amdgcn_readfirstlane((int)threadIdx.x >> 6);
    F.G = gridDim.x; { const int bx = blockIdx.x; F.vcu = (F.G % 8 == 0) ? (bx % 8) * (F.G / 8) + bx / 8 : bx; }
    unsigned char* ws = args.ws; unsigned char* dob = (unsigned char*)args.out;
    const float* x = args.in[0]; const float* mem = args.in[1];
    const float *ln_mix_pre = args.in[2], *ln_mix_post = args.in[3], *ln_ffn_pre = args.in[4], *ln_ffn_post = args.in[5], *ln_mem = args.in[6];
    bf16* H = (bf16*)(dob + DO_H); bf16* MERGED = H; bf16* MEMN = (bf16*)(dob + DO_MEMN);
    bf16 *WCAT = (bf16*)(dob + DO_WCAT), *WOUT = (bf16*)(dob + DO_WOUT), *WGU = (bf16*)(dob + DO_WGU), *WD = (bf16*)(dob + DO_WD);
    bf16 *WIN = (bf16*)(ws + WS_WIN), *WKV = (bf16*)(ws + WS_WKV), *MEMKV = (bf16*)(ws + WS_MEMKV), *MIX = (bf16*)(ws + WS_MIX);
    bf16 *GV = (bf16*)(ws + WS_GV), *KB = (bf16*)(ws + WS_KB), *VB = (bf16*)(ws + WS_VB), *GATES = (bf16*)(ws + WS_GATES);
    float* KMEAN = (float*)(ws + WS_KMEAN);
    float *Y = (float*)(ws + WS_Y), *FF = (float*)(ws + WS_F), *X1 = (float*)(ws + WS_X1); bf16 *HID = (bf16*)(ws + WS_HID), *H2 = (bf16*)(ws + WS_H2);
    const int gw = F.vcu * NWAVES + F.wave, NGW = F.G * NWAVES;
    volatile LAS unsigned* MISC = (volatile LAS unsigned*)(F.lds + (LDS_BYTES - 64));
    if (F.wave == 0 && lane_id() == 0) { MISC[0] = 0u; MISC[1] = 0u; }
    __syncthreads();
    unsigned* barw = (unsigned*)(ws + WS_CTL) + 4096;
    XcdBarrier bar; bar.bar = barw; bar.x = 0; bar.st = MISC;

#define IN(k) (args.ph_lo <= (k) && (k) < args.ph_hi)
#define SEAM(k) do { if (IN(k) && IN((k) + 1)) { if ((k) == 0) { grid.sync(); bar = xcd_barrier_post(barw, MISC, F.wave); } else xcd_barrier(bar, F.wave); } } while (0)
    if (IN(0)) {
        LAS float* scr = (LAS float*)(F.lds + F.wave * 16384);
        const int lane0 = opq(lane_id());
        constexpr int I_IN = 16 * (INW / 32), I_KV = 16 * 32, I_A = 12 * 32, I_C = 8 * 32, I_O = 16 * 32, I_G = 16 * (DFF / 32), I_D = (DFF / 64) * 32;
        constexpr int NITEMS = I_IN + I_KV + 2 * I_A + I_C + I_O + 2 * I_G + I_D;
        for (int it = gw; it < NITEMS; it += NGW) {
            int r = it;
            if (r < I_IN) { p0_transpose_item(args.in[7], 1024, INW, WIN, 1024, 0, 0, scr, r, lane0); continue; } r -= I_IN;
            if (r < I_KV) { p0_transpose_item(args.in[13], 1024, 1024, WKV, 1024, 0, 0, scr, r, lane0); continue; } r -= I_KV;
            if (r < I_A) { p0_transpose_item(args.in[14], 768, 1024, WCAT, 2048, 0, 0, scr, r, lane0); continue; } r -= I_A;
            if (r < I_A) { p0_transpose_item(args.in[15], 768, 1024, WCAT, 2048, 768, 0, scr, r, lane0); continue; } r -= I_A;
            if (r < I_C) { p0_transpose_item(args.in[16], 512, 1024, WCAT, 2048, 1536, 0, scr, r, lane0); continue; } r -= I_C;
            if (r < I_O) { p0_transpose_item(args.in[17], 1024, 1024, WOUT, 1024, 0, 0, scr, r, lane0); continue; } r -= I_O;
            if (r < I_G) { p0_transpose_item(args.in[18], 1024, DFF, WGU, 1024, 0, 1, scr, r, lane0); continue; } r -= I_G;
            if (r < I_G) { p0_transpose_item(args.in[19], 1024, DFF, WGU, 1024, 0, 2, scr, r, lane0); continue; } r -= I_G;
            p0_transpose_item(args.in[20], DFF, 1024, WD, DFF, 0, 0, scr, r, lane0);
        }
        for (int m = gw; m < T; m += NGW) rms_row_bf16(x + (size_t)m * DM, ln_mix_pre, H + (size_t)m * DM, lane0);
        for (int m = gw; m < TM; m += NGW) rms_row_bf16(mem + (size_t)m * DM, ln_mem, MEMN + (size_t)m * DM, lane0);
        if (blockIdx.x == 0) for (int i = F.wave * 64 + lane0; i < XCD_BAR_WORDS; i += NWAVES * 64) barw[i] = 0u;
        for (int i = blockIdx.x * (NWAVES * 64) + F.wave * 64 + lane0; i < BATCH * NBLK * 768; i += F.G * NWAVES * 64) KMEAN[i] = 0.f;
    }
    SEAM(0);
    if (IN(1)) {
        pg8::Gemm g{H, WIN, T, INW, 1024}; pg8::StaticOrder S; S.init(T, INW, F.G, (int)blockIdx.x);
        pg8::EpiProj E{MIX, GV, KB, VB, GATES, KMEAN};
        if (DBG_P1 & 1) pg8::gemm_phase<pg8::EpiProj, pg8::StaticOrder, true, true>(F.lds, g, S, E, F.wave);
        pg8::Gemm g2{MEMN, WKV, TM, 1024, 1024}; pg8::StaticOrder S2; S2.init(TM, 1024, F.G, (int)blockIdx.x);
        pg8::EpiBf16Plain E2{MEMKV, 1024};
        if (DBG_P1 & 2) pg8::gemm_phase<pg8::EpiBf16Plain, pg8::StaticOrder, true, true>(F.lds, g2, S2, E2, F.wave);
    }
    SEAM(1);
    if (IN(2)) {
#if DBG_NAIVE_GMLP
    gmlp_body(F, GV, args.in[8], args.in[9], args.in[10], args.in[11], MIX);
#else
    mix2::gmlp_phase(F.lds, F.wave, F.vcu, F.G, GV, args.in[8], args.in[9], args.in[10], args.in[11], MIX);
#endif
#if DBG_NAIVE_MOBA
    moba_body(F, MIX, KB, VB, KMEAN, args.in[12]);
#else
    { __syncthreads();
      const mattn::AttnTensors AT{(const mattn::bf16*)MIX, (const mattn::bf16*)KB, (const mattn::bf16*)VB, (mattn::bf16*)MIX, KMEAN, args.in[12]};
      mattn::attn_phase<8>((char*)lds_raw, AT, F.vcu, F.G);
      __syncthreads(); }
#endif
#if DBG_NAIVE_MEMATTN
    memattn_body(F, MIX, MEMKV);
#else
    mix2::memattn_phase(F.lds, F.wave, F.vcu, F.G, MIX, MEMKV);
#endif
    }
    SEAM(2);
    if (IN(3)) {
        pg8::Gemm g{MIX, WCAT, T, 1024, 2048}; pg8::StaticOrder S; S.init(T, 1024, F.G, (int)blockIdx.x);
        pg8::EpiMerge E{GATES, MERGED};
        pg8::gemm_phase<pg8::EpiMerge, pg8::StaticOrder, true, true, true>(F.lds, g, S, E, F.wave);
    }
    SEAM(3);
    if (IN(4)) {
        pg8::Gemm g{MERGED, WOUT, T, 1024, 1024}; pg8::StaticOrder S; S.init(T, 1024, F.G, (int)blockIdx.x);
        pg8::EpiF32 E{Y, 1024};
        pg8::gemm_phase<pg8::EpiF32, pg8::StaticOrder, true, true>(F.lds, g, S, E, F.wave);
    }
    SEAM(4);
    if (IN(5)) for (int m = gw; m < T; m += NGW) post_norm_row(x + (size_t)m * DM, Y + (size_t)m * DM, ln_mix_post, X1 + (size_t)m * DM, ln_ffn_pre, H2 + (size_t)m * DM, lane_id());
    SEAM(5);
    if (IN(6)) {
        pg8::Gemm g{H2, WGU, T, 2 * DFF, 1024}; pg8::StaticOrder S; S.init(T, 2 * DFF, F.G, (int)blockIdx.x);
        pg8::EpiSwiGLU E{HID, DFF};
        pg8::gemm_phase<pg8::EpiSwiGLU, pg8::StaticOrder, true, true>(F.lds, g, S, E, F.wave);
    }
    SEAM(6);
    if (IN(7)) {
        pg8::Gemm g{HID, WD, T, 1024, DFF}; pg8::StaticOrder S; S.init(T, 1024, F.G, (int)blockIdx.x);
        pg8::EpiF32 E{FF, 1024};
        pg8::gemm_phase<pg8::EpiF32, pg8::StaticOrder, true, true>(F.lds, g, S, E, F.wave);
    }
    SEAM(7);
    if (IN(8)) for (int m = gw; m < T; m += NGW) post_norm_row(X1 + (size_t)m * DM, FF + (size_t)m * DM, ln_ffn_post, args.out + (size_t)m * DM, nullptr, nullptr, lane_id());
}

extern "C" void kernel_launch(void* const* d_in, const int* in_sizes, int n_in, void* d_out, int out_size, void* d_ws, size_t ws_size, hipStream_t stream) {
    static int grid = 0;
    if (grid == 0) {
        if (n_in != 21 || out_size != T * DM || ws_size < WS_NEED) { fprintf(stderr, "kernel_launch: unexpected shapes (n_in %d out %d ws %zu)\n", n_in, out_size, ws_size); grid = -1; return; }
        int dev = 0, cus = 0, per_cu = 0;
        if (hipGetDevice(&dev) != hipSuccess || hipDeviceGetAttribute(&cus, hipDeviceAttributeMultiprocessorCount, dev) != hipSuccess) { grid = -1; return; }
        if (hipFuncSetAttribute((const void*)mega_fwd, hipFuncAttributeMaxDynamicSharedMemorySize, LDS_BYTES) != hipSuccess) { fprintf(stderr, "kernel_launch: hipFuncSetAttribute failed\n"); grid = -1; return; }
        if (hipOccupancyMaxActiveBlocksPerMultiprocessor(&per_cu, (const void*)mega_fwd, NWAVES * 64, LDS_BYTES) != hipSuccess || per_cu < 1) { fprintf(stderr, "kernel_launch: occupancy query says %d\n", per_cu); per_cu = 1; }
        (void)hipGetLastError();
        grid = cus;
    }
    if (grid < 0) return;
    Args a{};
    for (int i = 0; i < 21; ++i) a.in[i] = (const float*)d_in[i];
    a.out = (float*)d_out; a.ws = (unsigned char*)d_ws;
#ifndef MK_PER_PHASE
#define MK_PER_PHASE 0
#endif
    if (MK_PER_PHASE) {
        for (int p = 0; p < 9; ++p) { a.ph_lo = p; a.ph_hi = p + 1; hipLaunchKernelGGL(mega_fwd, dim3(grid), dim3(NWAVES * 64), LDS_BYTES, stream, a); }
    } else {
        a.ph_lo = 0; a.ph_hi = 9;
        void* kargs[] = {&a};
        hipError_t e = hipLaunchCooperativeKernel((const void*)mega_fwd, dim3(grid), dim3(NWAVES * 64), kargs, LDS_BYTES, stream);
        if (e != hipSuccess) fprintf(stderr, "kernel_launch: cooperative launch failed: %s (grid %d)\n", hipGetErrorString(e), grid);
    }
}
```

Measured before the change: 1.789 ms.

## Tile gate layout, restage gMLP output via LDS, pack activations, drop first grid sync

Gate sigmoid outputs are now stored in a per-wave, per-tile contiguous layout, so the merge GEMM epilogue reads them with lane-contiguous vector loads instead of strided row accesses. The gMLP phase computes LayerNorm statistics in one pass over eight rows at a time, prefetches the next group's inputs, and stages results through LDS so the gated multiply writes coalesced 16-byte stores rather than scalar read-modify-writes. GELU and sigmoid use a paired exp2/rcp form. The barrier-word reset moves to a host memset before launch, which removes the initial grid.sync. Debug-only DUP_MASK repetition paths are also added; they are off by default.

```diff
diff --git a/kernel.hip b/kernel.hip
--- a/kernel.hip
+++ b/kernel.hip
@@ -104,12 +104,25 @@
 typedef float f32x2_t __attribute__((ext_vector_type(2))); typedef __bf16 bf16x2_t __attribute__((ext_vector_type(2)));
 __device__ __forceinline__ unsigned cvt_pk_bf16(float lo, float hi) { f32x2_t v = {lo, hi}; bf16x2_t b = __builtin_convertvector(v, bf16x2_t); return __builtin_bit_cast(unsigned, b); }
 
+typedef float f32x2 __attribute__((ext_vector_type(2)));
+__device__ __forceinline__ f32x2 gelu_pk(f32x2 x) {
+    constexpr float A = -2.0f * LOG2E * 0.7978845608028654f, B = A * 0.044715f;
+    const f32x2 q = x * ((x * x) * B + A);
+    f32x2 d; d.x = __builtin_amdgcn_exp2f(q.x); d.y = __builtin_amdgcn_exp2f(q.y); d = d + 1.0f;
+    f32x2 r; r.x = __builtin_amdgcn_rcpf(d.x); r.y = __builtin_amdgcn_rcpf(d.y);
+    return x * r;
+}
+__device__ __forceinline__ f32x2 sigmoid_pk(f32x2 x) {
+    const f32x2 q = x * (-LOG2E);
+    f32x2 d; d.x = __builtin_amdgcn_exp2f(q.x); d.y = __builtin_amdgcn_exp2f(q.y); d = d + 1.0f;
+    f32x2 r; r.x = __builtin_amdgcn_rcpf(d.x); r.y = __builtin_amdgcn_rcpf(d.y);
+    return r;
+}
 template <int ACT> __device__ __forceinline__ f32x4 act4(f32x4 v, float sc) {
     if (ACT == 0) return v * sc;
-    f32x4 o;
-#pragma unroll
-    for (int j = 0; j < 4; ++j) o[j] = (ACT == 1) ? gelu_tanh(v[j]) : fast_sigmoid(v[j]);
-    return o;
+    const f32x2 a = (ACT == 1) ? gelu_pk((f32x2){v[0], v[1]}) : sigmoid_pk((f32x2){v[0], v[1]});
+    const f32x2 b = (ACT == 1) ? gelu_pk((f32x2){v[2], v[3]}) : sigmoid_pk((f32x2){v[2], v[3]});
+    return (f32x4){a.x, a.y, b.x, b.y};
 }
 template <int ACT> __device__ __forceinline__ void store_tile_bf16(const f32x4 (&acc)[2][2][4][2], bf16_t* base, int ld, int row0, int col0, float sc) {
 #pragma unroll
@@ -120,6 +133,17 @@
             for (int bj = 0; bj < 2; ++bj) { const f32x4 v0 = act4<ACT>(acc[ai][bj][m][0], sc), v1 = act4<ACT>(acc[ai][bj][m][1], sc);
                 u32x4 w; w.x = cvt_pk_bf16(v0[0], v0[1]); w.y = cvt_pk_bf16(v0[2], v0[3]); w.z = cvt_pk_bf16(v1[0], v1[1]); w.w = cvt_pk_bf16(v1[2], v1[3]);
                 *(u32x4*)(rowp + bj * HALF) = w; } }
+}
+__device__ __forceinline__ size_t gate_tile_off(int pm, int seg, int pn, int wave) { return ((((size_t)pm * 3 + seg) * 4 + pn) * 8 + wave) * (16 * 512); }
+__device__ __forceinline__ void store_gate_tile(const f32x4 (&acc)[2][2][4][2], bf16_t* tile, int lane) {
+#pragma unroll
+    for (int ai = 0; ai < 2; ++ai)
+#pragma unroll
+        for (int m = 0; m < 4; ++m)
+#pragma unroll
+            for (int bj = 0; bj < 2; ++bj) { const f32x4 v0 = act4<2>(acc[ai][bj][m][0], 1.f), v1 = act4<2>(acc[ai][bj][m][1], 1.f);
+                u32x4 w; w.x = cvt_pk_bf16(v0[0], v0[1]); w.y = cvt_pk_bf16(v0[2], v0[3]); w.z = cvt_pk_bf16(v1[0], v1[1]); w.w = cvt_pk_bf16(v1[2], v1[3]);
+                *(u32x4*)(tile + ((ai * 4 + m) * 2 + bj) * 512 + lane * 8) = w; }
 }
 struct EpiProj {
     static constexpr bool PERM = true, AFTER_DRAIN = false;
@@ -155,7 +179,7 @@
         else store_tile_bf16<0>(acc, gates, 3072, row0, (pn - 17) * 256 + cw, 1.f);
 #else
         else if (pn < 17) store_tile_bf16<0>(acc, mix, 2048, row0, 1536 + (pn - 15) * 256 + cw, C2M);
-        else store_tile_bf16<2>(acc, gates, 3072, row0, (pn - 17) * 256 + cw, 1.f);
+        else store_gate_tile(acc, gates + gate_tile_off(u.pm, (pn - 17) >> 2, (pn - 17) & 3, wr * 4 + wc), fq * 16 + fr);
 #endif
     }
 };
@@ -204,28 +228,30 @@
     __device__ __forceinline__ bool want_mid(int t) const { return t == 12 || t == 24; }
     __device__ __forceinline__ void mid(f32x4 (&acc)[2][2][4][2], const Unit& u, int t, int wr, int wc, int fr, int fq) const {
         const int seg = (t == 12) ? 0 : 1;
-        int row0 = u.pm * BM + wr * 64 + fr; asm volatile("" : "+v"(row0));
-        const int col0 = u.pn * BM + wc * 32 + 8 * fq;
+        int lane8 = (fq * 16 + fr) * 8; asm volatile("" : "+v"(lane8));
+        const bf16_t* ga_p = gates + gate_tile_off(u.pm, seg, u.pn, wr * 4 + wc) + lane8;
+        const bf16_t* gb_p = gates + gate_tile_off(u.pm, seg + 1, u.pn, wr * 4 + wc) + lane8;
 #pragma unroll
         for (int ai = 0; ai < 2; ++ai)
 #pragma unroll
-            for (int m = 0; m < 4; ++m) { const bf16_t* gp = gates + (size_t)(row0 + ai * HALF + m * 16) * 3072 + seg * 1024 + col0;
-#pragma unroll
-                for (int bj = 0; bj < 2; ++bj) { const u32x4 ga = *(const u32x4*)(gp + bj * HALF), gb = *(const u32x4*)(gp + 1024 + bj * HALF);
+            for (int m = 0; m < 4; ++m)
+#pragma unroll
+                for (int bj = 0; bj < 2; ++bj) { const int jo = ((ai * 4 + m) * 2 + bj) * 512; const u32x4 ga = *(const u32x4*)(ga_p + jo), gb = *(const u32x4*)(gb_p + jo);
 #pragma unroll
                     for (int e = 0; e < 8; ++e) { const unsigned wa = ga[e >> 1], wb = gb[e >> 1];
                         const float a = __uint_as_float((e & 1) ? (wa & 0xffff0000u) : (wa << 16)), b = __uint_as_float((e & 1) ? (wb & 0xffff0000u) : (wb << 16));
-                        acc[ai][bj][m][e >> 2][e & 3] *= a * __builtin_amdgcn_rcpf(b); } } }
+                        acc[ai][bj][m][e >> 2][e & 3] *= a * __builtin_amdgcn_rcpf(b); } }
     }
     __device__ __forceinline__ void operator()(const f32x4 (&acc)[2][2][4][2], const Unit& u, int wr, int wc, int fr, int fq) const {
         int row0 = u.pm * BM + wr * 64 + fr; asm volatile("" : "+v"(row0));
         const int col0 = u.pn * BM + wc * 32 + 8 * fq;
+        const bf16_t* ga_p = gates + gate_tile_off(u.pm, 2, u.pn, wr * 4 + wc) + (fq * 16 + fr) * 8;
 #pragma unroll
         for (int ai = 0; ai < 2; ++ai)
 #pragma unroll
             for (int m = 0; m < 4; ++m) { const size_t r = (size_t)(row0 + ai * HALF + m * 16);
 #pragma unroll
-                for (int bj = 0; bj < 2; ++bj) { const u32x4 ga = *(const u32x4*)(gates + r * 3072 + 2048 + col0 + bj * HALF); float o[8];
+                for (int bj = 0; bj < 2; ++bj) { const u32x4 ga = *(const u32x4*)(ga_p + ((ai * 4 + m) * 2 + bj) * 512); float o[8];
 #pragma unroll
                     for (int e = 0; e < 8; ++e) { const unsigned wa = ga[e >> 1]; o[e] = acc[ai][bj][m][e >> 2][e & 3] * __uint_as_float((e & 1) ? (wa & 0xffff0000u) : (wa << 16)); }
                     u32x4 w; w.x = cvt_pk_bf16(o[0], o[1]); w.y = cvt_pk_bf16(o[2], o[3]); w.z = cvt_pk_bf16(o[4], o[5]); w.w = cvt_pk_bf16(o[6], o[7]);
@@ -605,28 +631,47 @@
 __device__ __forceinline__ float bfhi(unsigned w) { return __uint_as_float(w & 0xffff0000u); }
 #define MFMA32(a, b, c) __builtin_amdgcn_mfma_f32_32x32x16_bf16(a, b, c, 0, 0, 0)
 
-constexpr int G_VN = 1024, G_W = 1024 + 32768;
-__device__ __forceinline__ void gmlp_phase(ldsp lds, int wave, int vcu, int G, const bf16* gv, const float* gain, const float* bias, const float* wsp, const float* bsp, bf16* mix) {
+constexpr int G_VN = 1024, G_W = 1024 + 32768, G_OUT = 1024 + 65536;
+__device__ __forceinline__ void gmlp_phase(ldsp lds, int wave, int vcu, int G, const bf16* gv, const float* gain, const float* bias, const float* wsp, const float* bsp, bf16* mix, bf16* dummy = nullptr) {
     const int lane = (int)__builtin_amdgcn_mbcnt_hi(~0u, __builtin_amdgcn_mbcnt_lo(~0u, 0u)), tid = wave * 64 + lane, r32 = lane & 31, hi = lane >> 5;
     __attribute__((address_space(3))) float* stats = (__attribute__((address_space(3))) float*)lds;
     for (int chunk = vcu; chunk < T / CHUNK; chunk += G) {
         const int base = chunk * CHUNK;
-        for (int rr = 0; rr < 16; ++rr) { const int row = wave * 16 + rr;
-            const unsigned long long* gp = (const unsigned long long*)(gv + (size_t)(base + row) * 768) + lane;
-            float v[12]; float s = 0.f;
-#pragma unroll
-            for (int j = 0; j < 3; ++j) { const unsigned long long w = gp[64 * j]; const unsigned lo = (unsigned)w, hw = (unsigned)(w >> 32);
-                v[4 * j] = bflo(lo); v[4 * j + 1] = bfhi(lo); v[4 * j + 2] = bflo(hw); v[4 * j + 3] = bfhi(hw); s += (v[4 * j] + v[4 * j + 1]) + (v[4 * j + 2] + v[4 * j + 3]); }
-            const float mu = wave_sum(s) * (1.f / 768.f); float q = 0.f;
-#pragma unroll
-            for (int j = 0; j < 12; ++j) { const float d = v[j] - mu; q += d * d; }
-            const float rstd = rsqrtf(wave_sum(q) * (1.f / 768.f) + EPS);
-            if (lane == 0) { stats[2 * row] = mu; stats[2 * row + 1] = rstd; } }
+#pragma unroll
+        for (int bt = 0; bt < 2; ++bt) {
+            unsigned long long w[8][3];
+#pragma unroll
+            for (int i = 0; i < 8; ++i) { const unsigned long long* gp = (const unsigned long long*)(gv + (size_t)(base + wave * 16 + bt * 8 + i) * 768) + lane;
+#pragma unroll
+                for (int jj = 0; jj < 3; ++jj) w[i][jj] = gp[64 * jj]; }
+            float s[8], q[8];
+#pragma unroll
+            for (int i = 0; i < 8; ++i) { float a = 0.f, b = 0.f;
+#pragma unroll
+                for (int jj = 0; jj < 3; ++jj) { const unsigned lo = (unsigned)w[i][jj], hw = (unsigned)(w[i][jj] >> 32);
+                    const float v0 = bflo(lo), v1 = bfhi(lo), v2 = bflo(hw), v3 = bfhi(hw); a += (v0 + v1) + (v2 + v3); b += (v0 * v0 + v1 * v1) + (v2 * v2 + v3 * v3); }
+                s[i] = a; q[i] = b; }
+#pragma unroll
+            for (int o = 1; o < 64; o <<= 1) {
+#pragma unroll
+                for (int i = 0; i < 8; ++i) { s[i] += __shfl_xor(s[i], o); q[i] += __shfl_xor(q[i], o); } }
+            if (lane < 8) { float mu = 0.f, qq = 0.f;
+#pragma unroll
+                for (int i = 0; i < 8; ++i) if (lane == i) { mu = s[i]; qq = q[i]; }
+                mu *= (1.f / 768.f); const float var = fmaxf(qq * (1.f / 768.f) - mu * mu, 0.f);
+                const int row = wave * 16 + bt * 8 + lane; stats[2 * row] = mu; stats[2 * row + 1] = rsqrtf(var + EPS); }
+        }
         __syncthreads();
+        u32x4 gvw[4], uw[4], uwn[4]; f32x4v ww[4][2];
+#define GMLP_LOAD(gg, UW) do { _Pragma("unroll") for (int k = 0; k < 4; ++k) { const int id = tid + 512 * k, s_ = id >> 4, c_ = id & 15; \
+            gvw[k] = *(const u32x4*)(gv + (size_t)(base + s_) * 768 + (gg) * 128 + c_ * 8); \
+            ww[k][0] = *(const f32x4v*)(wsp + (size_t)(gg) * 16384 + s_ * 128 + c_ * 8); ww[k][1] = *(const f32x4v*)(wsp + (size_t)(gg) * 16384 + s_ * 128 + c_ * 8 + 4); \
+            UW[k] = *(const u32x4*)(mix + (size_t)(base + s_) * 2048 + (gg) * 128 + c_ * 8); } } while (0)
+        GMLP_LOAD(0, uw);
         for (int g = 0; g < 6; ++g) {
 #pragma unroll
             for (int k = 0; k < 4; ++k) { const int id = tid + 512 * k, s = id >> 4, c = id & 15, ch = g * 128 + c * 8;
-                const u32x4 w = *(const u32x4*)(gv + (size_t)(base + s) * 768 + ch);
+                const u32x4 w = gvw[k];
                 const f32x4v g0 = *(const f32x4v*)(gain + ch), g1 = *(const f32x4v*)(gain + ch + 4), b0 = *(const f32x4v*)(bias + ch), b1 = *(const f32x4v*)(bias + ch + 4);
                 const float mu = stats[2 * s], rs = stats[2 * s + 1];
                 u32x4 o;
@@ -636,13 +681,13 @@
                 o.w = cvt2((bflo(w.w) - mu) * rs * g1[2] + b1[2], (bfhi(w.w) - mu) * rs * g1[3] + b1[3]);
                 *(__attribute__((address_space(3))) u32x4*)(lds + G_VN + (c >> 2) * 8192 + s * 64 + (c & 3) * 16) = o;
                 const int t = s;
-                const f32x4v w0 = *(const f32x4v*)(wsp + (size_t)g * 16384 + t * 128 + c * 8), w1 = *(const f32x4v*)(wsp + (size_t)g * 16384 + t * 128 + c * 8 + 4);
-                float wv[8] = {w0[0], w0[1], w0[2], w0[3], w1[0], w1[1], w1[2], w1[3]};
-#pragma unroll
-                for (int j = 0; j < 8; ++j) if (c * 8 + j > t) wv[j] = 0.f;
+                float wv[8] = {ww[k][0][0], ww[k][0][1], ww[k][0][2], ww[k][0][3], ww[k][1][0], ww[k][1][1], ww[k][1][2], ww[k][1][3]};
+#pragma unroll
+                for (int jj = 0; jj < 8; ++jj) if (c * 8 + jj > t) wv[jj] = 0.f;
                 u32x4 ow; ow.x = cvt2(wv[0], wv[1]); ow.y = cvt2(wv[2], wv[3]); ow.z = cvt2(wv[4], wv[5]); ow.w = cvt2(wv[6], wv[7]);
                 *(__attribute__((address_space(3))) u32x4*)(lds + G_W + t * 256 + ((c ^ (t & 15)) << 4)) = ow; }
             __syncthreads();
+            if (g < 5) GMLP_LOAD(g + 1, uwn);
             const int tb = wave & 3, dh = wave >> 2;
             f32x16 acc0 = {}, acc1 = {};
             const int trow = 32 * tb + r32;
@@ -655,15 +700,27 @@
             }
 #pragma unroll
             for (int r = 0; r < 16; ++r) { const int tl = 32 * tb + crow(r, hi); const float bs = bsp[g * CHUNK + tl];
-                bf16* mp = mix + (size_t)(base + tl) * 2048 + g * 128 + dh * 64 + r32;
-                mp[0] = (bf16)f2bf(bf2f(mp[0]) * (acc0[r] + bs)); mp[32] = (bf16)f2bf(bf2f(mp[32]) * (acc1[r] + bs)); }
+                __attribute__((address_space(3))) float* op = (__attribute__((address_space(3))) float*)(lds + G_OUT) + tl * 128 + dh * 64 + r32;
+                op[0] = acc0[r] + bs; op[32] = acc1[r] + bs; }
             __syncthreads();
+#pragma unroll
+            for (int k = 0; k < 4; ++k) { const int id = tid + 512 * k, t = id >> 4, c = id & 15;
+                const f32x4v m0 = *(__attribute__((address_space(3))) const f32x4v*)(lds + G_OUT + t * 512 + c * 32), m1 = *(__attribute__((address_space(3))) const f32x4v*)(lds + G_OUT + t * 512 + c * 32 + 16);
+                const u32x4 u = uw[k]; u32x4 o;
+                o.x = cvt2(bflo(u.x) * m0[0], bfhi(u.x) * m0[1]); o.y = cvt2(bflo(u.y) * m0[2], bfhi(u.y) * m0[3]);
+                o.z = cvt2(bflo(u.z) * m1[0], bfhi(u.z) * m1[1]); o.w = cvt2(bflo(u.w) * m1[2], bfhi(u.w) * m1[3]);
+                const size_t mo = (size_t)(base + t) * 2048 + g * 128 + c * 8;
+                *(u32x4*)(dummy ? dummy + (mo & 0x7ffff8u) : mix + mo) = o; }
+#pragma unroll
+            for (int k = 0; k < 4; ++k) uw[k] = uwn[k];
         }
+#undef GMLP_LOAD
+        __syncthreads();
     }
 }
 
 constexpr int M_V = 65536, M_WS = 131072, M_LDS = 131072 + 2048;
-__device__ __forceinline__ void memattn_phase(ldsp lds, int wave, int vcu, int G, bf16* mix, const bf16* memkv) {
+__device__ __forceinline__ void memattn_phase(ldsp lds, int wave, int vcu, int G, bf16* mix, const bf16* memkv, bf16* dummy = nullptr) {
     const int lane = (int)__builtin_amdgcn_mbcnt_hi(~0u, __builtin_amdgcn_mbcnt_lo(~0u, 0u)), tid = wave * 64 + lane, r32 = lane & 31, hi = lane >> 5;
     __attribute__((address_space(3))) float* wsf = (__attribute__((address_space(3))) float*)(lds + M_WS) + wave * 64;
     for (int task = vcu; task < BATCH * MH * 4; task += G) {
@@ -723,7 +780,7 @@
             if (hi == 0) wsf[32 + r32] = 1.0f / lsum;
 #pragma unroll
             for (int r = 0; r < 16; ++r) { const float f = wsf[32 + crow(r, hi)];
-                bf16* op = mix + (size_t)(t0 + crow(r, hi)) * 2048 + 1536 + h * 128 + r32;
+                const size_t oo = (size_t)(t0 + crow(r, hi)) * 2048 + 1536 + h * 128 + r32; bf16* op = dummy ? dummy + (oo & 0x7fffffu) : mix + oo;
 #pragma unroll
                 for (int dq = 0; dq < 4; ++dq) op[dq * 32] = (bf16)f2bf(o[dq][r] * f); }
         }
@@ -802,6 +859,10 @@
     }
     __syncthreads();
 }
+#ifndef DUP_MASK
+#define DUP_MASK 0
+#endif
+#define REPS(k) (((DUP_MASK >> (k)) & 1) ? 2 : 1)
 #ifndef DBG_NAIVE_GMLP
 #define DBG_NAIVE_GMLP 0
 #endif
@@ -1004,11 +1065,12 @@
     if (F.wave == 0 && lane_id() == 0) { MISC[0] = 0u; MISC[1] = 0u; }
     __syncthreads();
     unsigned* barw = (unsigned*)(ws + WS_CTL) + 4096;
-    XcdBarrier bar; bar.bar = barw; bar.x = 0; bar.st = MISC;
+    if (args.ph_lo < 0) grid.sync();
+    XcdBarrier bar = xcd_barrier_post(barw, MISC, F.wave);
 
 #define IN(k) (args.ph_lo <= (k) && (k) < args.ph_hi)
-#define SEAM(k) do { if (IN(k) && IN((k) + 1)) { if ((k) == 0) { grid.sync(); bar = xcd_barrier_post(barw, MISC, F.wave); } else xcd_barrier(bar, F.wave); } } while (0)
-    if (IN(0)) {
+#define SEAM(k) do { if (IN(k) && IN((k) + 1)) xcd_barrier(bar, F.wave); } while (0)
+    if (IN(0)) for (int rep_ = 0; rep_ < REPS(0); ++rep_) {
         LAS float* scr = (LAS float*)(F.lds + F.wave * 16384);
         const int lane0 = opq(lane_id());
         constexpr int I_IN = 16 * (INW / 32), I_KV = 16 * 32, I_A = 12 * 32, I_C = 8 * 32, I_O = 16 * 32, I_G = 16 * (DFF / 32), I_D = (DFF / 64) * 32;
@@ -1027,11 +1089,10 @@
         }
         for (int m = gw; m < T; m += NGW) rms_row_bf16(x + (size_t)m * DM, ln_mix_pre, H + (size_t)m * DM, lane0);
         for (int m = gw; m < TM; m += NGW) rms_row_bf16(mem + (size_t)m * DM, ln_mem, MEMN + (size_t)m * DM, lane0);
-        if (blockIdx.x == 0) for (int i = F.wave * 64 + lane0; i < XCD_BAR_WORDS; i += NWAVES * 64) barw[i] = 0u;
         for (int i = blockIdx.x * (NWAVES * 64) + F.wave * 64 + lane0; i < BATCH * NBLK * 768; i += F.G * NWAVES * 64) KMEAN[i] = 0.f;
     }
     SEAM(0);
-    if (IN(1)) {
+    if (IN(1)) for (int rep_ = 0; rep_ < REPS(1); ++rep_) {
         pg8::Gemm g{H, WIN, T, INW, 1024}; pg8::StaticOrder S; S.init(T, INW, F.G, (int)blockIdx.x);
         pg8::EpiProj E{MIX, GV, KB, VB, GATES, KMEAN};
         if (DBG_P1 & 1) pg8::gemm_phase<pg8::EpiProj, pg8::StaticOrder, true, true>(F.lds, g, S, E, F.wave);
@@ -1045,6 +1106,7 @@
     gmlp_body(F, GV, args.in[8], args.in[9], args.in[10], args.in[11], MIX);
 #else
     mix2::gmlp_phase(F.lds, F.wave, F.vcu, F.G, GV, args.in[8], args.in[9], args.in[10], args.in[11], MIX);
+    if (DUP_MASK & 0x200) mix2::gmlp_phase(F.lds, F.wave, F.vcu, F.G, GV, args.in[8], args.in[9], args.in[10], args.in[11], MIX, (bf16*)(ws + 490 * MiB));
 #endif
 #if DBG_NAIVE_MOBA
     moba_body(F, MIX, KB, VB, KMEAN, args.in[12]);
@@ -1058,36 +1120,37 @@
     memattn_body(F, MIX, MEMKV);
 #else
     mix2::memattn_phase(F.lds, F.wave, F.vcu, F.G, MIX, MEMKV);
+    if (DUP_MASK & 0x400) mix2::memattn_phase(F.lds, F.wave, F.vcu, F.G, MIX, MEMKV, (bf16*)(ws + 490 * MiB));
 #endif
     }
     SEAM(2);
-    if (IN(3)) {
+    if (IN(3)) for (int rep_ = 0; rep_ < REPS(3); ++rep_) {
         pg8::Gemm g{MIX, WCAT, T, 1024, 2048}; pg8::StaticOrder S; S.init(T, 1024, F.G, (int)blockIdx.x);
         pg8::EpiMerge E{GATES, MERGED};
         pg8::gemm_phase<pg8::EpiMerge, pg8::StaticOrder, true, true, true>(F.lds, g, S, E, F.wave);
     }
     SEAM(3);
-    if (IN(4)) {
+    if (IN(4)) for (int rep_ = 0; rep_ < REPS(4); ++rep_) {
         pg8::Gemm g{MERGED, WOUT, T, 1024, 1024}; pg8::StaticOrder S; S.init(T, 1024, F.G, (int)blockIdx.x);
         pg8::EpiF32 E{Y, 1024};
         pg8::gemm_phase<pg8::EpiF32, pg8::StaticOrder, true, true>(F.lds, g, S, E, F.wave);
     }
     SEAM(4);
-    if (IN(5)) for (int m = gw; m < T; m += NGW) post_norm_row(x + (size_t)m * DM, Y + (size_t)m * DM, ln_mix_post, X1 + (size_t)m * DM, ln_ffn_pre, H2 + (size_t)m * DM, lane_id());
+    if (IN(5)) for (int rep_ = 0; rep_ < REPS(5); ++rep_) for (int m = gw; m < T; m += NGW) post_norm_row(x + (size_t)m * DM, Y + (size_t)m * DM, ln_mix_post, X1 + (size_t)m * DM, ln_ffn_pre, H2 + (size_t)m * DM, lane_id());
     SEAM(5);
-    if (IN(6)) {
+    if (IN(6)) for (int rep_ = 0; rep_ < REPS(6); ++rep_) {
         pg8::Gemm g{H2, WGU, T, 2 * DFF, 1024}; pg8::StaticOrder S; S.init(T, 2 * DFF, F.G, (int)blockIdx.x);
         pg8::EpiSwiGLU E{HID, DFF};
         pg8::gemm_phase<pg8::EpiSwiGLU, pg8::StaticOrder, true, true>(F.lds, g, S, E, F.wave);
     }
     SEAM(6);
-    if (IN(7)) {
+    if (IN(7)) for (int rep_ = 0; rep_ < REPS(7); ++rep_) {
         pg8::Gemm g{HID, WD, T, 1024, DFF}; pg8::StaticOrder S; S.init(T, 1024, F.G, (int)blockIdx.x);
         pg8::EpiF32 E{FF, 1024};
         pg8::gemm_phase<pg8::EpiF32, pg8::StaticOrder, true, true>(F.lds, g, S, E, F.wave);
     }
     SEAM(7);
-    if (IN(8)) for (int m = gw; m < T; m += NGW) post_norm_row(X1 + (size_t)m * DM, FF + (size_t)m * DM, ln_ffn_post, args.out + (size_t)m * DM, nullptr, nullptr, lane_id());
+    if (IN(8)) for (int rep_ = 0; rep_ < REPS(8); ++rep_) for (int m = gw; m < T; m += NGW) post_norm_row(X1 + (size_t)m * DM, FF + (size_t)m * DM, ln_ffn_post, args.out + (size_t)m * DM, nullptr, nullptr, lane_id());
 }
 
 extern "C" void kernel_launch(void* const* d_in, const int* in_sizes, int n_in, void* d_out, int out_size, void* d_ws, size_t ws_size, hipStream_t stream) {
@@ -1112,6 +1175,7 @@
         for (int p = 0; p < 9; ++p) { a.ph_lo = p; a.ph_hi = p + 1; hipLaunchKernelGGL(mega_fwd, dim3(grid), dim3(NWAVES * 64), LDS_BYTES, stream, a); }
     } else {
         a.ph_lo = 0; a.ph_hi = 9;
+        (void)hipMemsetAsync((unsigned char*)d_ws + WS_CTL + 4096 * 4, 0, XCD_BAR_WORDS * 4, stream);
         void* kargs[] = {&a};
         hipError_t e = hipLaunchCooperativeKernel((const void*)mega_fwd, dim3(grid), dim3(NWAVES * 64), kargs, LDS_BYTES, stream);
         if (e != hipSuccess) fprintf(stderr, "kernel_launch: cooperative launch failed: %s (grid %d)\n", hipGetErrorString(e), grid);
```

New measurement: 1.700 ms. -5.0%, faster.
